# Optimization experiments

Hardware: AMD Instinct MI355X
Metric: run time of the kernel (lower is better)

Reference implementation:

```python
"""Two layers of a hybrid autoregressive decoder trunk (causal everywhere).

Layer 0 (even): pre-RMSNorm -> one combined input projection whose columns are split between
  (A) a multi-scale causal pooling mixer (4 channel groups, trailing windows 2/4/8/16,
      mean minus identity, per-group linear map, per-channel scale) and
  (B) gated DeltaNet linear attention (4 heads of 128, short causal conv on q/k/v,
      per-head data-dependent decay, delta-rule update, chunked WY form + scan over chunks,
      gated per-head RMSNorm output);
  the two outputs are concatenated and mapped by one output projection.
Layer 1 (odd): pre-RMSNorm -> one combined input projection feeding
  (C) native sparse attention (16 query heads of 64, 4 GQA groups) with a compressed-block
      branch, a selected-block branch (top-k blocks gathered per token, shared per group) and
      a sliding-window branch, each with its own K/V, mixed by learned sigmoid gates; ALiBi
      distance penalties on every branch; one output projection.
Every layer then cross-attends (4 heads) into 256 memory tokens and applies a squared-ReLU MLP,
each a pre-RMSNorm residual sub-layer. A final RMSNorm closes the trunk.

Inputs:  x (BATCH, SEQ, D_MODEL), mem (BATCH, 256, D_MODEL), per-layer weights (stacked over layers).
Output:  (BATCH, SEQ, D_MODEL).
"""
import math
import jax
import jax.numpy as jnp
from jax import lax

D_MODEL = 1024
BATCH = 8
SEQ = 4096
DEPTH = 2

MEM_LEN = 256
EPS = 1e-6
NEG_INF = -1e30
FORCE_SCORE = 1e4

POOL_WIDTH = D_MODEL // 2
POOL_WINDOWS = (2, 4, 8, 16)
POOL_GROUPS = len(POOL_WINDOWS)
POOL_GROUP_DIM = POOL_WIDTH // POOL_GROUPS
DN_WIDTH = D_MODEL - POOL_WIDTH
DN_HEAD_DIM = 128
DN_HEADS = DN_WIDTH // DN_HEAD_DIM
DN_CONV = 4
DN_CHUNK = 64
A_SIZES = (POOL_WIDTH, DN_WIDTH, DN_WIDTH, DN_WIDTH, DN_WIDTH, DN_HEADS, DN_HEADS)
IN_A_COLS = POOL_WIDTH + 4 * DN_WIDTH + 2 * DN_HEADS

NSA_HEAD_DIM = 64
NSA_HEADS = D_MODEL // NSA_HEAD_DIM
NSA_GROUPS = 4
NSA_REP = NSA_HEADS // NSA_GROUPS
NSA_KV = NSA_GROUPS * NSA_HEAD_DIM
CMP_LEN = 32
CMP_STRIDE = 16
CMP_HIDDEN = 2 * NSA_HEAD_DIM
SLC_LEN = 64
SLC_TOP = 16
WINDOW = 512
NSA_QBLOCK = 32
C_SIZES = (D_MODEL, NSA_KV, NSA_KV, NSA_KV, NSA_KV, NSA_KV, NSA_KV, 3 * NSA_HEADS)
IN_C_COLS = D_MODEL + 6 * NSA_KV + 3 * NSA_HEADS

XA_HEADS = 4
XA_HEAD_DIM = D_MODEL // XA_HEADS
FF_DIM = 4 * D_MODEL

N_EVEN = (DEPTH + 1) // 2
N_ODD = DEPTH // 2


def rmsnorm(x, g):
    xf = x.astype(jnp.float32)
    y = xf * lax.rsqrt(jnp.mean(xf * xf, axis=-1, keepdims=True) + EPS)
    return (y * g.astype(jnp.float32)).astype(x.dtype)


def l2norm(x):
    return x * lax.rsqrt(jnp.sum(x * x, axis=-1, keepdims=True) + EPS)


def alibi_slopes(n_heads):
    h = jnp.arange(1, n_heads + 1, dtype=jnp.float32)
    return jnp.exp2(-8.0 * h / n_heads)


def split_cols(z, sizes):
    outs, start = [], 0
    for n in sizes:
        outs.append(z[..., start:start + n])
        start += n
    return outs


def causal_depthwise_conv(x, w):
    width, ch = w.shape
    return lax.conv_general_dilated(
        x, w[:, None, :].astype(x.dtype), window_strides=(1,), padding=[(width - 1, 0)],
        dimension_numbers=('NWC', 'WIO', 'NWC'), feature_group_count=ch)


def multiscale_pool(u, pool_w, pool_scale):
    b, s, _ = u.shape
    uf = u.astype(jnp.float32)
    pos1 = jnp.arange(1, s + 1, dtype=jnp.float32)[None, :, None]
    outs = []
    for gi, win in enumerate(POOL_WINDOWS):
        ug = uf[..., gi * POOL_GROUP_DIM:(gi + 1) * POOL_GROUP_DIM]
        csum = jnp.pad(jnp.cumsum(ug, axis=1), ((0, 0), (1, 0), (0, 0)))
        lower = jnp.pad(csum, ((0, 0), (win - 1, 0), (0, 0)))[:, :s]
        mean = (csum[:, 1:] - lower) / jnp.minimum(pos1, float(win))
        outs.append(mean - ug)
    y = jnp.stack(outs, axis=2)
    y = jnp.einsum('bsgc,gcd->bsgd', y, pool_w.astype(jnp.float32)).reshape(b, s, POOL_WIDTH)
    return (y * pool_scale.astype(jnp.float32)).astype(u.dtype)


def gated_delta_rule(q, k, v, beta, log_decay):
    b, h, s, dk = q.shape
    dv = v.shape[-1]
    c = DN_CHUNK
    n = s // c
    q = q * (dk ** -0.5)
    q, k, v = (a.reshape(b, h, n, c, a.shape[-1]) for a in (q, k, v))
    beta = beta.reshape(b, h, n, c)
    gc = jnp.cumsum(log_decay.reshape(b, h, n, c), axis=-1)
    causal = jnp.tril(jnp.ones((c, c), dtype=bool))
    strict = jnp.tril(jnp.ones((c, c), dtype=bool), -1)
    diff = gc[..., :, None] - gc[..., None, :]
    decay_mat = jnp.where(causal, jnp.exp(jnp.where(causal, diff, 0.0)), 0.0)
    kb = k * beta[..., None]
    a_low = jnp.where(strict, jnp.einsum('bhnid,bhnjd->bhnij', kb, k) * decay_mat, 0.0)
    eye = jnp.eye(c, dtype=jnp.float32)
    t_mat = lax.linalg.triangular_solve(eye + a_low, jnp.broadcast_to(eye, a_low.shape),
                                        left_side=True, lower=True, unit_diagonal=True)
    w_c = jnp.matmul(t_mat, kb * jnp.exp(gc)[..., None])
    u_c = jnp.matmul(t_mat, v * beta[..., None])
    attn = jnp.where(causal, jnp.einsum('bhnid,bhnjd->bhnij', q, k) * decay_mat, 0.0)

    def step(state, xs):
        q_i, k_i, w_i, u_i, attn_i, gc_i = xs
        v_new = u_i - jnp.matmul(w_i, state)
        o_i = jnp.matmul(q_i * jnp.exp(gc_i)[..., None], state) + jnp.matmul(attn_i, v_new)
        g_last = gc_i[..., -1]
        k_dec = k_i * jnp.exp(g_last[..., None] - gc_i)[..., None]
        state = state * jnp.exp(g_last)[..., None, None] + jnp.einsum('bhcd,bhce->bhde', k_dec, v_new)
        return state, o_i

    xs = tuple(jnp.moveaxis(a, 2, 0) for a in (q, k, w_c, u_c, attn, gc))
    state0 = jnp.zeros((b, h, dk, dv), jnp.float32)
    _, o = lax.scan(step, state0, xs)
    return jnp.moveaxis(o, 0, 2).reshape(b, h, s, dv)


def gated_deltanet(q, k, v, gate, beta_logit, alpha_logit, conv_w, a_log, dt_bias, o_norm):
    b, s, _ = q.shape
    f32 = jnp.float32
    qkv = jax.nn.silu(causal_depthwise_conv(jnp.concatenate([q, k, v], axis=-1), conv_w))
    qkv = jnp.transpose(qkv.astype(f32).reshape(b, s, 3, DN_HEADS, DN_HEAD_DIM), (2, 0, 3, 1, 4))
    qh, kh, vh = l2norm(qkv[0]), l2norm(qkv[1]), qkv[2]
    beta = jnp.transpose(jax.nn.sigmoid(beta_logit.astype(f32)), (0, 2, 1))
    log_decay = -jnp.exp(a_log.astype(f32)) * jax.nn.softplus(alpha_logit.astype(f32) + dt_bias.astype(f32))
    o = gated_delta_rule(qh, kh, vh, beta, jnp.transpose(log_decay, (0, 2, 1)))
    o = jnp.transpose(o, (0, 2, 1, 3))
    o = rmsnorm(o, o_norm) * jax.nn.silu(gate.astype(f32).reshape(b, s, DN_HEADS, DN_HEAD_DIM))
    return o.reshape(b, s, DN_WIDTH).astype(q.dtype)


def pool_delta_mixer(h, w_in, pool_w, pool_scale, conv_w, a_log, dt_bias, o_norm, w_out):
    z = h @ w_in
    u, q, k, v, gate, beta_l, alpha_l = split_cols(z, A_SIZES)
    y_pool = multiscale_pool(u, pool_w, pool_scale)
    y_dn = gated_deltanet(q, k, v, gate, beta_l, alpha_l, conv_w, a_log, dt_bias, o_norm)
    return jnp.concatenate([y_pool, y_dn], axis=-1) @ w_out


def compress_kv(kv, pe, w1, w2):
    b, s, g, d = kv.shape
    n_str = s // CMP_STRIDE
    per = CMP_LEN // CMP_STRIDE
    n_cmp = n_str - per + 1
    c = kv.reshape(b, n_str, CMP_STRIDE, g, d)
    blocks = jnp.concatenate([c[:, j:j + n_cmp] for j in range(per)], axis=2)
    blocks = blocks + pe[None, None, :, None, :].astype(kv.dtype)
    flat = jnp.transpose(blocks, (0, 1, 3, 2, 4)).reshape(b, n_cmp, g, CMP_LEN * d)
    return jax.nn.silu(flat @ w1) @ w2


def nsa_attention(q, kc, vc, ks, vs, kw, vw, gate_logit, pe_k, w1_k, w2_k, pe_v, w1_v, w2_v):
    b, s, _ = q.shape
    dt = q.dtype
    f32 = jnp.float32
    g_, r_, d_ = NSA_GROUPS, NSA_REP, NSA_HEAD_DIM
    qh = q.reshape(b, s, g_, r_, d_)
    ck = compress_kv(kc.reshape(b, s, g_, d_), pe_k, w1_k, w2_k)
    cv = compress_kv(vc.reshape(b, s, g_, d_), pe_v, w1_v, w2_v)
    n_cmp = ck.shape[1]
    n_slc = s // SLC_LEN
    top_n = min(SLC_TOP, n_slc)
    ks_b = jnp.transpose(ks.reshape(b, n_slc, SLC_LEN, g_, d_), (0, 3, 1, 2, 4))
    vs_b = jnp.transpose(vs.reshape(b, n_slc, SLC_LEN, g_, d_), (0, 3, 1, 2, 4))
    kw_p = jnp.pad(kw.reshape(b, s, g_, d_), ((0, 0), (WINDOW, 0), (0, 0), (0, 0)))
    vw_p = jnp.pad(vw.reshape(b, s, g_, d_), ((0, 0), (WINDOW, 0), (0, 0), (0, 0)))
    gates = jax.nn.sigmoid(gate_logit.astype(f32)).reshape(b, s, g_, r_, 3)
    slopes = alibi_slopes(NSA_HEADS).reshape(g_, r_)
    scale = d_ ** -0.5
    c_lo = jnp.arange(n_cmp) * CMP_STRIDE
    cmp_end = c_lo + CMP_LEN - 1
    s_lo = jnp.arange(n_slc) * SLC_LEN
    overlap = jnp.clip(jnp.minimum(c_lo[:, None] + CMP_LEN, s_lo[None, :] + SLC_LEN)
                       - jnp.maximum(c_lo[:, None], s_lo[None, :]), 0, None).astype(f32) / CMP_LEN
    blk = jnp.arange(n_slc)
    in_blk = jnp.arange(SLC_LEN)
    win_off = jnp.arange(WINDOW + NSA_QBLOCK)
    b_idx = jnp.arange(b)[:, None, None, None]
    g_idx = jnp.arange(g_)[None, :, None, None]

    def one_block(i):
        q0 = i * NSA_QBLOCK
        qb = lax.dynamic_slice_in_dim(qh, q0, NSA_QBLOCK, axis=1)
        t = q0 + jnp.arange(NSA_QBLOCK)
        dist_c = (t[:, None] - cmp_end[None, :]).astype(f32)
        ok_c = dist_c >= 0
        sc = jnp.einsum('bqgrd,bcgd->bgrqc', qb, ck).astype(f32) * scale
        sc = jnp.where(ok_c, sc - slopes[:, :, None, None] * dist_c, NEG_INF)
        p_cmp = jnp.where(jnp.any(ok_c, axis=-1)[:, None], jax.nn.softmax(sc, axis=-1), 0.0)
        o_cmp = jnp.einsum('bgrqc,bcgd->bqgrd', p_cmp.astype(dt), cv)
        imp = jnp.einsum('bgrqc,cn->bgqn', p_cmp, overlap)
        cur = t[:, None] // SLC_LEN
        forced = (blk[None, :] == 0) | (blk[None, :] == cur) | (blk[None, :] == cur - 1)
        causal_blk = blk[None, :] * SLC_LEN <= t[:, None]
        imp = jnp.where(forced, FORCE_SCORE, jnp.where(causal_blk, imp, -1.0))
        _, idx = lax.top_k(imp, top_n)
        kg = ks_b[b_idx, g_idx, idx]
        vg = vs_b[b_idx, g_idx, idx]
        dist_s = (t[None, None, :, None, None] - (idx[..., None] * SLC_LEN + in_blk)).astype(f32)
        ss = jnp.einsum('bqgrd,bgqnld->bgrqnl', qb, kg).astype(f32) * scale
        ss = jnp.where(dist_s[:, :, None] >= 0,
                       ss - slopes[None, :, :, None, None, None] * dist_s[:, :, None], NEG_INF)
        p_slc = jax.nn.softmax(ss.reshape(b, g_, r_, NSA_QBLOCK, -1), axis=-1).reshape(ss.shape)
        o_slc = jnp.einsum('bgrqnl,bgqnld->bqgrd', p_slc.astype(dt), vg)
        kwb = lax.dynamic_slice_in_dim(kw_p, q0, WINDOW + NSA_QBLOCK, axis=1)
        vwb = lax.dynamic_slice_in_dim(vw_p, q0, WINDOW + NSA_QBLOCK, axis=1)
        kpos = q0 - WINDOW + win_off
        dist_w = t[:, None] - kpos[None, :]
        ok_w = (dist_w >= 0) & (dist_w < WINDOW) & (kpos[None, :] >= 0)
        sw = jnp.einsum('bqgrd,bkgd->bgrqk', qb, kwb).astype(f32) * scale
        sw = jnp.where(ok_w, sw - slopes[:, :, None, None] * dist_w.astype(f32), NEG_INF)
        p_win = jax.nn.softmax(sw, axis=-1)
        o_win = jnp.einsum('bgrqk,bkgd->bqgrd', p_win.astype(dt), vwb)
        gb = lax.dynamic_slice_in_dim(gates, q0, NSA_QBLOCK, axis=1)
        o = gb[..., 0:1] * o_cmp + gb[..., 1:2] * o_slc + gb[..., 2:3] * o_win
        return o.reshape(b, NSA_QBLOCK, NSA_HEADS * d_).astype(dt)

    out = lax.map(one_block, jnp.arange(s // NSA_QBLOCK))
    return jnp.moveaxis(out, 0, 1).reshape(b, s, NSA_HEADS * d_)


def nsa_mixer(h, w_in, pe_k, w1_k, w2_k, pe_v, w1_v, w2_v, w_out):
    z = h @ w_in
    q, kc, vc, ks, vs, kw, vw, gl = split_cols(z, C_SIZES)
    return nsa_attention(q, kc, vc, ks, vs, kw, vw, gl, pe_k, w1_k, w2_k, pe_v, w1_v, w2_v) @ w_out


def memory_xattn(h, mem_h, wq, wk, wv, wo):
    b, s, _ = h.shape
    m = mem_h.shape[1]
    q = (h @ wq).reshape(b, s, XA_HEADS, XA_HEAD_DIM)
    k = (mem_h @ wk).reshape(b, m, XA_HEADS, XA_HEAD_DIM)
    v = (mem_h @ wv).reshape(b, m, XA_HEADS, XA_HEAD_DIM)
    sc = jnp.einsum('bshd,bmhd->bhsm', q, k).astype(jnp.float32) * (XA_HEAD_DIM ** -0.5)
    p = jax.nn.softmax(sc, axis=-1).astype(h.dtype)
    o = jnp.einsum('bhsm,bmhd->bshd', p, v).reshape(b, s, D_MODEL)
    return o @ wo


def squared_relu_mlp(h, w1, w2):
    return jnp.square(jax.nn.relu(h @ w1)) @ w2


def setup_inputs(seed: int = 0) -> dict:
    key = jax.random.key(seed)
    keys = iter(jax.random.split(key, 40))
    f32 = jnp.float32

    def dense(shape, fan_in):
        return jax.random.normal(next(keys), shape, f32) * (fan_in ** -0.5)

    def gain(shape):
        return 1.0 + 0.05 * jax.random.normal(next(keys), shape, f32)

    ne, no, dep = N_EVEN, N_ODD, DEPTH
    x = jax.random.normal(next(keys), (BATCH, SEQ, D_MODEL), f32)
    mem = jax.random.normal(next(keys), (BATCH, MEM_LEN, D_MODEL), f32)
    a_ln = gain((ne, D_MODEL))
    a_w_in = dense((ne, D_MODEL, IN_A_COLS), D_MODEL)
    a_pool_w = dense((ne, POOL_GROUPS, POOL_GROUP_DIM, POOL_GROUP_DIM), POOL_GROUP_DIM)
    a_pool_scale = gain((ne, POOL_WIDTH))
    a_conv_w = dense((ne, DN_CONV, 3 * DN_WIDTH), DN_CONV)
    a_a_log = jnp.log(jax.random.uniform(next(keys), (ne, DN_HEADS), f32, 1.0, 16.0))
    dt_init = jnp.exp(jax.random.uniform(next(keys), (ne, DN_HEADS), f32, math.log(1e-3), math.log(1e-1)))
    a_dt_bias = dt_init + jnp.log(-jnp.expm1(-dt_init))
    a_o_norm = gain((ne, DN_HEAD_DIM))
    a_w_out = dense((ne, D_MODEL, D_MODEL), D_MODEL)
    c_ln = gain((no, D_MODEL))
    c_w_in = dense((no, D_MODEL, IN_C_COLS), D_MODEL)
    c_pe_k = 0.1 * jax.random.normal(next(keys), (no, CMP_LEN, NSA_HEAD_DIM), f32)
    c_w1_k = dense((no, CMP_LEN * NSA_HEAD_DIM, CMP_HIDDEN), CMP_LEN * NSA_HEAD_DIM)
    c_w2_k = dense((no, CMP_HIDDEN, NSA_HEAD_DIM), CMP_HIDDEN)
    c_pe_v = 0.1 * jax.random.normal(next(keys), (no, CMP_LEN, NSA_HEAD_DIM), f32)
    c_w1_v = dense((no, CMP_LEN * NSA_HEAD_DIM, CMP_HIDDEN), CMP_LEN * NSA_HEAD_DIM)
    c_w2_v = dense((no, CMP_HIDDEN, NSA_HEAD_DIM), CMP_HIDDEN)
    c_w_out = dense((no, D_MODEL, D_MODEL), D_MODEL)
    xa_ln = gain((dep, D_MODEL))
    xa_mem_ln = gain((dep, D_MODEL))
    xa_wq = dense((dep, D_MODEL, D_MODEL), D_MODEL)
    xa_wk = dense((dep, D_MODEL, D_MODEL), D_MODEL)
    xa_wv = dense((dep, D_MODEL, D_MODEL), D_MODEL)
    xa_wo = dense((dep, D_MODEL, D_MODEL), D_MODEL)
    ff_ln = gain((dep, D_MODEL))
    ff_w1 = dense((dep, D_MODEL, FF_DIM), D_MODEL)
    ff_w2 = dense((dep, FF_DIM, D_MODEL), FF_DIM)
    final_ln = gain((D_MODEL,))
    return {'x': x, 'mem': mem,
            'a_ln': a_ln, 'a_w_in': a_w_in, 'a_pool_w': a_pool_w, 'a_pool_scale': a_pool_scale,
            'a_conv_w': a_conv_w, 'a_a_log': a_a_log, 'a_dt_bias': a_dt_bias, 'a_o_norm': a_o_norm,
            'a_w_out': a_w_out,
            'c_ln': c_ln, 'c_w_in': c_w_in, 'c_pe_k': c_pe_k, 'c_w1_k': c_w1_k, 'c_w2_k': c_w2_k,
            'c_pe_v': c_pe_v, 'c_w1_v': c_w1_v, 'c_w2_v': c_w2_v, 'c_w_out': c_w_out,
            'xa_ln': xa_ln, 'xa_mem_ln': xa_mem_ln, 'xa_wq': xa_wq, 'xa_wk': xa_wk, 'xa_wv': xa_wv,
            'xa_wo': xa_wo,
            'ff_ln': ff_ln, 'ff_w1': ff_w1, 'ff_w2': ff_w2, 'final_ln': final_ln}


def reference(x, mem,
              a_ln, a_w_in, a_pool_w, a_pool_scale, a_conv_w, a_a_log, a_dt_bias, a_o_norm, a_w_out,
              c_ln, c_w_in, c_pe_k, c_w1_k, c_w2_k, c_pe_v, c_w1_v, c_w2_v, c_w_out,
              xa_ln, xa_mem_ln, xa_wq, xa_wk, xa_wv, xa_wo,
              ff_ln, ff_w1, ff_w2, final_ln):
    for l in range(DEPTH):
        i = l // 2
        if l % 2 == 0:
            x = x + pool_delta_mixer(rmsnorm(x, a_ln[i]), a_w_in[i], a_pool_w[i], a_pool_scale[i],
                                     a_conv_w[i], a_a_log[i], a_dt_bias[i], a_o_norm[i], a_w_out[i])
        else:
            x = x + nsa_mixer(rmsnorm(x, c_ln[i]), c_w_in[i], c_pe_k[i], c_w1_k[i], c_w2_k[i],
                              c_pe_v[i], c_w1_v[i], c_w2_v[i], c_w_out[i])
        x = x + memory_xattn(rmsnorm(x, xa_ln[l]), rmsnorm(mem, xa_mem_ln[l]),
                             xa_wq[l], xa_wk[l], xa_wv[l], xa_wo[l])
        x = x + squared_relu_mlp(rmsnorm(x, ff_ln[l]), ff_w1[l], ff_w2[l])
    return rmsnorm(x, final_ln)
```

## Files before the change

kernel.hip:

```cpp
#include <hip/hip_runtime.h>
#include <hip/hip_cooperative_groups.h>
#include <cstdio>
#include <cstdint>
namespace cg = cooperative_groups;
namespace pg8 {
#define PG8_LAS __attribute__((address_space(3)))
typedef unsigned short bf16_t;
typedef short bf16x8 __attribute__((ext_vector_type(8)));
typedef float f32x4 __attribute__((ext_vector_type(4)));
typedef unsigned u32x4 __attribute__((ext_vector_type(4)));
constexpr int BM = 256, BK = 64, HALF = 128, HTB = HALF * BK * 2  , STAGE_BYTES = 8 * HTB, NXCD = 8, WGM = 8;

__host__ __device__ __forceinline__ int lds_byte(int r, int c) { const int st = (r >> 4) * 2 + (c >> 5), rr = r & 15, cc = c & 31, ob = rr * 64 + cc * 2; return st * 1024 + (ob ^ (((ob >> 9) & 1) << 5)); }
__host__ __device__ __forceinline__ void stage_rc(int b, int& R, int& C) { const int st = b / 1024, sb = b % 1024, swz = sb ^ (((sb >> 9) & 1) << 5); R = (st >> 1) * 16 + swz / 64; C = (st & 1) * 32 + (swz % 64) / 2; }
__host__ __device__ __forceinline__ int perm32(int rho) { const int n = rho >> 4, i = rho & 15; return 8 * (i >> 2) + 4 * n + (i & 3); }

struct Unit { int pm, pn, ui, kind; };
struct Gemm { const bf16_t* A; const bf16_t* Bt; int M, N, K; const bf16_t* A2 = nullptr; const bf16_t* Bt2 = nullptr; };

struct StaticOrder {
    int nM, nN, nwg, G, c;
    __host__ __device__ void init(int M, int N, int G_, int c_) { nM = M / BM; nN = N / BM; nwg = nM * nN; G = G_; c = c_; }
    __host__ __device__ bool next(int i, Unit& u) const {
        const long L = (long)i * G + c; if (L >= nwg) return false;
        int wgid = (int)L; { const int q = nwg / NXCD, r = nwg % NXCD, xcd = wgid % NXCD, off = wgid / NXCD; wgid = (xcd < r ? xcd * (q + 1) : r * (q + 1) + (xcd - r) * q) + off; }
        const int nig = WGM * nN, gid = wgid / nig, fm = gid * WGM, gsz = (nM - fm) < WGM ? (nM - fm) : WGM;
        u.pm = fm + ((wgid % nig) % gsz); u.pn = (wgid % nig) / gsz; u.ui = i; u.kind = 0; return true;
    }
    __device__ __forceinline__ void a_ready(const Unit&) const {}
    __device__ __forceinline__ void done(const Unit&) const {}
};
__device__ __forceinline__ unsigned cvt_pk_bf16(float lo, float hi) { unsigned r; asm volatile("v_cvt_pk_bf16_f32 %0, %1, %2" : "=v"(r) : "v"(lo), "v"(hi)); return r; }
typedef float f32x2 __attribute__((ext_vector_type(2)));
typedef float f32x2 __attribute__((ext_vector_type(2)));
template <class Epi, class Sched, bool ALIGN_EPI = false, bool SP2 = false>
__device__ __forceinline__ void gemm_phase(PG8_LAS unsigned char* lds, const Gemm g, const Sched& S, const Epi& E) {
    int tid_l = threadIdx.x; asm volatile("" : "+v"(tid_l));
    const int tid = tid_l, wid = __builtin_amdgcn_readfirstlane(tid >> 6), lane = tid & 63, wr = wid >> 2, wc = wid & 3, fr = lane & 15, fq = lane >> 4;
    const int K = g.K, nt = K / BK;
    unsigned voffA[2], voffB[2];
#pragma unroll
    for (int i = 0; i < 2; ++i) { int R, C; stage_rc(tid * 16 + i * 8192, R, C); const int Rb = Epi::PERM ? ((R & ~31) + perm32(R & 31)) : R;
        voffA[i] = (unsigned)(R * K + C) * 2u; voffB[i] = (unsigned)(Rb * K + C) * 2u; }
    const size_t kstep = (size_t)(BK * 2);
    const size_t hstep = (size_t)HALF * K * 2;
    const size_t tstep = 2 * hstep;
    const unsigned ldsw = (unsigned)wid * 1024u;
    const int aoff = lds_byte(wr * 64 + fr, fq * 8), boff = lds_byte(wc * 32 + fr, fq * 8);
#define PG8_SA(b, h) (((b) * 2 + (h)) * HTB)
#define PG8_SB(b, h) ((4 + (b) * 2 + (h)) * HTB)
#define PG8_STAGE(bufoff, gbase, voff) do { _Pragma("unroll") for (int _i = 0; _i < 2; ++_i) \
        __builtin_amdgcn_global_load_lds((const unsigned*)((const char*)(gbase) + (voff)[_i]), (PG8_LAS unsigned*)(lds + (bufoff) + ldsw + _i * 8192), 16, 0, 0); } while (0)
#define PG8_LDA(dst, b, h) do { _Pragma("unroll") for (int m = 0; m < 4; ++m) _Pragma("unroll") for (int k = 0; k < 2; ++k) dst[m][k] = *(const PG8_LAS bf16x8*)(lds + PG8_SA(b, h) + aoff + m * 2048 + k * 1024); } while (0)
#define PG8_LDB(dst, b, h) do { _Pragma("unroll") for (int n = 0; n < 2; ++n) _Pragma("unroll") for (int k = 0; k < 2; ++k) dst[n][k] = *(const PG8_LAS bf16x8*)(lds + PG8_SB(b, h) + boff + n * 2048 + k * 1024); } while (0)
#define PG8_MMA(ai, bj, At, Bt) do { __builtin_amdgcn_s_setprio(1); _Pragma("unroll") for (int m = 0; m < 4; ++m) _Pragma("unroll") for (int n = 0; n < 2; ++n) _Pragma("unroll") for (int k = 0; k < 2; ++k) \
        acc[ai][bj][m][n] = __builtin_amdgcn_mfma_f32_16x16x32_bf16(Bt[n][k], At[m][k], acc[ai][bj][m][n], 0, 0, 0); __builtin_amdgcn_s_setprio(0); } while (0)
#define PG8_WAIT_V(n) asm volatile("s_waitcnt vmcnt(" #n ")" ::: "memory")
#define PG8_WAIT_L(n) asm volatile("s_waitcnt lgkmcnt(" #n ")" ::: "memory")
#define PG8_BAR __builtin_amdgcn_s_barrier()
#define PG8_SCHED __builtin_amdgcn_sched_barrier(0)
    Unit cur, nxt; int ui = 0;
    if (!S.next(0, cur)) return;
    f32x4 acc[2][2][4][2];
#pragma unroll
    for (int a = 0; a < 2; ++a)
#pragma unroll
        for (int b = 0; b < 2; ++b)
#pragma unroll
            for (int m = 0; m < 4; ++m)
#pragma unroll
                for (int n = 0; n < 2; ++n) acc[a][b][m][n] = (f32x4){0.f, 0.f, 0.f, 0.f};
    bf16x8 At[4][2], B0[2][2], B1[2][2];
    const char* cA = (const char*)(cur.kind ? g.A2 : g.A) + (size_t)cur.pm * tstep; const char* cB = (const char*)(cur.kind ? g.Bt2 : g.Bt) + (size_t)cur.pn * tstep;
    S.a_ready(cur);
    if constexpr (SP2) {
        PG8_STAGE(PG8_SB(0, 0), cB, voffB); PG8_STAGE(PG8_SB(0, 1), cB + hstep, voffB); PG8_STAGE(PG8_SA(0, 0), cA, voffA); PG8_STAGE(PG8_SA(0, 1), cA + hstep, voffA);
        if (wr == 1) PG8_BAR;
        PG8_WAIT_V(2); PG8_BAR;
        PG8_STAGE(PG8_SB(1, 0), cB + kstep, voffB); PG8_STAGE(PG8_SA(1, 0), cA + kstep, voffA); PG8_STAGE(PG8_SB(1, 1), cB + hstep + kstep, voffB);
        PG8_WAIT_V(6); PG8_BAR;
    } else {
        PG8_STAGE(PG8_SB(0, 0), cB, voffB); PG8_STAGE(PG8_SA(0, 0), cA, voffA); PG8_STAGE(PG8_SB(0, 1), cB + hstep, voffB); PG8_STAGE(PG8_SA(0, 1), cA + hstep, voffA);
        if (wr == 1) PG8_BAR;
        PG8_WAIT_V(4); PG8_BAR;
        PG8_STAGE(PG8_SB(1, 0), cB + kstep, voffB); PG8_STAGE(PG8_SA(1, 0), cA + kstep, voffA); PG8_STAGE(PG8_SB(1, 1), cB + hstep + kstep, voffB);
        PG8_WAIT_V(6); PG8_BAR;
    }
    for (;;) {
        const bool has_next = S.next(ui + 1, nxt);
        const char* nA = has_next ? (const char*)(nxt.kind ? g.A2 : g.A) + (size_t)nxt.pm * tstep : cA; const char* nB = has_next ? (const char*)(nxt.kind ? g.Bt2 : g.Bt) + (size_t)nxt.pn * tstep : cB;
        for (int t = 0; t < nt; t += 2) {
            const bool last = (t == nt - 2);
            const char* a1 = cA + (size_t)(t + 1) * kstep;
            const char* a2 = last ? nA : cA + (size_t)(t + 2) * kstep; const char* b2 = last ? nB : cB + (size_t)(t + 2) * kstep;
            const char* a3 = a2 + kstep; const char* b3 = b2 + kstep;
            if (last && has_next) S.a_ready(nxt);
            if constexpr (SP2) {
            PG8_LDB(B0, 0, 0); PG8_LDB(B1, 0, 1); PG8_SCHED; PG8_LDA(At, 0, 0); PG8_STAGE(PG8_SA(1, 1), a1 + hstep, voffA);
            PG8_WAIT_V(8); PG8_WAIT_L(0); PG8_BAR; PG8_MMA(0, 0, At, B0); PG8_MMA(0, 1, At, B1); PG8_BAR; PG8_SCHED;
            PG8_LDA(At, 0, 1); PG8_STAGE(PG8_SB(0, 0), b2, voffB); PG8_STAGE(PG8_SB(0, 1), b2 + hstep, voffB); PG8_STAGE(PG8_SA(0, 0), a2, voffA);
            PG8_WAIT_V(8); PG8_WAIT_L(0); PG8_BAR; PG8_MMA(1, 0, At, B0); PG8_MMA(1, 1, At, B1); PG8_BAR; PG8_SCHED;
            PG8_LDB(B0, 1, 0); PG8_LDB(B1, 1, 1); PG8_SCHED; PG8_LDA(At, 1, 0); PG8_STAGE(PG8_SA(0, 1), a2 + hstep, voffA);
            PG8_WAIT_V(8); PG8_WAIT_L(0); PG8_BAR; PG8_MMA(0, 0, At, B0); PG8_MMA(0, 1, At, B1); PG8_BAR; PG8_SCHED;
            PG8_LDA(At, 1, 1); PG8_STAGE(PG8_SB(1, 0), b3, voffB); PG8_STAGE(PG8_SB(1, 1), b3 + hstep, voffB); PG8_STAGE(PG8_SA(1, 0), a3, voffA);
            PG8_WAIT_V(8); PG8_WAIT_L(0); PG8_BAR; PG8_MMA(1, 0, At, B0); PG8_MMA(1, 1, At, B1); PG8_BAR; PG8_SCHED;
            } else {
            PG8_LDB(B0, 0, 0); PG8_SCHED; PG8_LDA(At, 0, 0); PG8_STAGE(PG8_SA(1, 1), a1 + hstep, voffA);
            PG8_WAIT_L(8); PG8_BAR; PG8_WAIT_L(0); PG8_MMA(0, 0, At, B0); PG8_BAR; PG8_SCHED;
            PG8_LDB(B1, 0, 1); PG8_STAGE(PG8_SB(0, 0), b2, voffB);
            PG8_BAR; PG8_WAIT_L(0); PG8_MMA(0, 1, At, B1); PG8_BAR;
            PG8_LDA(At, 0, 1); PG8_STAGE(PG8_SA(0, 0), a2, voffA);
            PG8_BAR; PG8_WAIT_L(0); PG8_MMA(1, 0, At, B0); PG8_BAR; PG8_SCHED;
            PG8_STAGE(PG8_SB(0, 1), b2 + hstep, voffB);
            PG8_WAIT_V(6); PG8_BAR; PG8_MMA(1, 1, At, B1); PG8_BAR;
            PG8_LDB(B0, 1, 0); PG8_SCHED; PG8_LDA(At, 1, 0); PG8_STAGE(PG8_SA(0, 1), a2 + hstep, voffA);
            PG8_WAIT_L(8); PG8_BAR; PG8_WAIT_L(0); PG8_MMA(0, 0, At, B0); PG8_BAR; PG8_SCHED;
            PG8_LDB(B1, 1, 1); PG8_STAGE(PG8_SB(1, 0), b3, voffB);
            PG8_BAR; PG8_WAIT_L(0); PG8_MMA(0, 1, At, B1); PG8_BAR;
            PG8_LDA(At, 1, 1); PG8_STAGE(PG8_SA(1, 0), a3, voffA);
            PG8_BAR; PG8_WAIT_L(0); PG8_MMA(1, 0, At, B0); PG8_BAR; PG8_SCHED;
            PG8_STAGE(PG8_SB(1, 1), b3 + hstep, voffB);
            PG8_WAIT_V(6); PG8_BAR; PG8_MMA(1, 1, At, B1); PG8_BAR;
            }
        }
        if constexpr (ALIGN_EPI) { if (wr == 0) PG8_BAR; }
        if constexpr (!Epi::AFTER_DRAIN) { E(acc, cur, wr, wc, fr, fq); S.done(cur); }
        if (!has_next) break;
#pragma unroll
        for (int a = 0; a < 2; ++a)
#pragma unroll
            for (int b = 0; b < 2; ++b)
#pragma unroll
                for (int m = 0; m < 4; ++m)
#pragma unroll
                    for (int n = 0; n < 2; ++n) acc[a][b][m][n] = (f32x4){0.f, 0.f, 0.f, 0.f};
        cur = nxt; cA = nA; cB = nB; ++ui;
        if constexpr (ALIGN_EPI) { if (wr == 1) PG8_BAR; }
    }
    PG8_WAIT_V(0);
    if constexpr (!ALIGN_EPI) { if (wr == 0) PG8_BAR; }
    PG8_BAR;
    if constexpr (Epi::AFTER_DRAIN) { E.fused(acc, cur, wr, wc, fr, fq, lds, wid, lane); S.done(cur); }
#undef PG8_SA
#undef PG8_SB
#undef PG8_STAGE
#undef PG8_LDA
#undef PG8_LDB
#undef PG8_MMA
#undef PG8_WAIT_V
#undef PG8_WAIT_L
#undef PG8_BAR
#undef PG8_SCHED
}
}
namespace pg8 {
struct DualOrder {
    StaticOrder s1, s2; int G, c;
    __host__ __device__ void init(int M1, int N1, int M2, int N2, int G_, int c_) { s1.init(M1, N1, 1, 0); s2.init(M2, N2, 1, 0); G = G_; c = c_; }
    __host__ __device__ bool next(int i, Unit& u) const {
        const long L = (long)i * G + c; if (L >= s1.nwg + s2.nwg) return false;
        if (L < s1.nwg) { s1.next((int)L, u); u.kind = 0; } else { s2.next((int)(L - s1.nwg), u); u.kind = 1; }
        u.ui = i; return true;
    }
    __device__ __forceinline__ void a_ready(const Unit&) const {}
    __device__ __forceinline__ void done(const Unit&) const {}
};
__device__ __forceinline__ float row_rstd(const float* ss, int row) {
    const f32x4* p = (const f32x4*)(ss + (size_t)row * 16);
    const f32x4 a = p[0], b = p[1], c = p[2], d = p[3];
    const float s = (((a[0] + a[1]) + (a[2] + a[3])) + ((b[0] + b[1]) + (b[2] + b[3]))) + (((c[0] + c[1]) + (c[2] + c[3])) + ((d[0] + d[1]) + (d[2] + d[3])));
    return rsqrtf(s * (1.0f / 1024.0f) + 1e-6f);
}
__device__ __forceinline__ u32x4 pack8(f32x4 v0, f32x4 v1) { u32x4 w; w.x = cvt_pk_bf16(v0[0], v0[1]); w.y = cvt_pk_bf16(v0[2], v0[3]); w.z = cvt_pk_bf16(v1[0], v1[1]); w.w = cvt_pk_bf16(v1[2], v1[3]); return w; }

template <int ACT  > struct EpiBf {
    static constexpr bool PERM = true, AFTER_DRAIN = false;
    bf16_t* O; int ldc; const PG8_LAS float* rs; float mul;
    __device__ __forceinline__ void operator()(const f32x4 (&acc)[2][2][4][2], const Unit& u, int wr, int wc, int fr, int fq) const {
        const int row0 = u.pm * BM + wr * 64 + fr, col0 = u.pn * BM + wc * 32 + 8 * fq;
#pragma unroll
        for (int ai = 0; ai < 2; ++ai)
#pragma unroll
            for (int m = 0; m < 4; ++m) { const int row = row0 + ai * HALF + m * 16; const float sc = rs ? mul * rs[256 * u.ui + ai * HALF + wr * 64 + m * 16 + fr] : mul; bf16_t* rowp = O + (size_t)row * ldc + col0;
#pragma unroll
                for (int bj = 0; bj < 2; ++bj) { f32x4 v0 = acc[ai][bj][m][0] * sc, v1 = acc[ai][bj][m][1] * sc;
                    if (ACT == 1) {
#pragma unroll
                        for (int j = 0; j < 4; ++j) { const float a = fmaxf(v0[j], 0.f), b = fmaxf(v1[j], 0.f); v0[j] = a * a; v1[j] = b * b; } }
                    *(u32x4*)(rowp + bj * HALF) = pack8(v0, v1); } }
    }
};
struct EpiF32 {
    static constexpr bool PERM = true, AFTER_DRAIN = false;
    float* C; int ldc;
    __device__ __forceinline__ void operator()(const f32x4 (&acc)[2][2][4][2], const Unit& u, int wr, int wc, int fr, int fq) const {
        const int row0 = u.pm * BM + wr * 64 + fr, col0 = u.pn * BM + wc * 32 + 8 * fq;
#pragma unroll
        for (int ai = 0; ai < 2; ++ai)
#pragma unroll
            for (int m = 0; m < 4; ++m) { float* rowp = C + (size_t)(row0 + ai * HALF + m * 16) * ldc + col0;
#pragma unroll
                for (int bj = 0; bj < 2; ++bj) { *(f32x4*)(rowp + bj * HALF) = acc[ai][bj][m][0]; *(f32x4*)(rowp + bj * HALF + 4) = acc[ai][bj][m][1]; } }
    }
};
template <bool F32RES> struct EpiRes {
    static constexpr bool PERM = true, AFTER_DRAIN = false;
    bf16_t* xh; float* ssout; const float* r32;
    __device__ __forceinline__ void operator()(const f32x4 (&acc)[2][2][4][2], const Unit& u, int wr, int wc, int fr, int fq) const {
        const int row0 = u.pm * BM + wr * 64 + fr, col0 = u.pn * BM + wc * 32 + 8 * fq;
#pragma unroll
        for (int ai = 0; ai < 2; ++ai) {
            u32x4 pre[4][2]; f32x4 pf[4][2][2];
#pragma unroll
            for (int m = 0; m < 4; ++m)
#pragma unroll
                for (int bj = 0; bj < 2; ++bj) { const size_t off = (size_t)(row0 + ai * HALF + m * 16) * 1024 + col0 + bj * HALF;
                    if (F32RES) { pf[m][bj][0] = *(const f32x4*)(r32 + off); pf[m][bj][1] = *(const f32x4*)(r32 + off + 4); } else pre[m][bj] = *(const u32x4*)(xh + off); }
            asm volatile("" ::: "memory"); __builtin_amdgcn_sched_barrier(0);
#pragma unroll
            for (int m = 0; m < 4; ++m) { const int row = row0 + ai * HALF + m * 16; float q = 0.f;
#pragma unroll
                for (int bj = 0; bj < 2; ++bj) { const size_t off = (size_t)row * 1024 + col0 + bj * HALF; f32x4 r0, r1;
                    if (F32RES) { r0 = pf[m][bj][0]; r1 = pf[m][bj][1]; }
                    else { const u32x4 p = pre[m][bj];
                        r0 = (f32x4){__uint_as_float(p.x << 16), __uint_as_float(p.x & 0xffff0000u), __uint_as_float(p.y << 16), __uint_as_float(p.y & 0xffff0000u)};
                        r1 = (f32x4){__uint_as_float(p.z << 16), __uint_as_float(p.z & 0xffff0000u), __uint_as_float(p.w << 16), __uint_as_float(p.w & 0xffff0000u)}; }
                    const f32x4 v0 = acc[ai][bj][m][0] + r0, v1 = acc[ai][bj][m][1] + r1;
                    q += ((v0[0] * v0[0] + v0[1] * v0[1]) + (v0[2] * v0[2] + v0[3] * v0[3])) + ((v1[0] * v1[0] + v1[1] * v1[1]) + (v1[2] * v1[2] + v1[3] * v1[3]));
                    *(u32x4*)(xh + off) = pack8(v0, v1); }
                q += __shfl_xor(q, 16); q += __shfl_xor(q, 32);
                if (fq == 0) ssout[(size_t)row * 16 + u.pn * 4 + wc] = q; }
            asm volatile("" ::: "memory"); __builtin_amdgcn_sched_barrier(0); }
    }
};
struct EpiInA {
    static constexpr bool PERM = true, AFTER_DRAIN = false;
    bf16_t* z; float* ba; const PG8_LAS float* rs;
    __device__ __forceinline__ void operator()(const f32x4 (&acc)[2][2][4][2], const Unit& u, int wr, int wc, int fr, int fq) const {
        const int row0 = u.pm * BM + wr * 64 + fr, col0 = u.pn * BM + wc * 32 + 8 * fq;
#pragma unroll
        for (int ai = 0; ai < 2; ++ai)
#pragma unroll
            for (int m = 0; m < 4; ++m) { const int row = row0 + ai * HALF + m * 16; const float sc = rs[256 * u.ui + ai * HALF + wr * 64 + m * 16 + fr];
                if (u.pn < 10) { bf16_t* rowp = z + (size_t)row * 2560 + col0;
#pragma unroll
                    for (int bj = 0; bj < 2; ++bj) *(u32x4*)(rowp + bj * HALF) = pack8(acc[ai][bj][m][0] * sc, acc[ai][bj][m][1] * sc);
                } else if (wc == 0 && fq == 0) { *(f32x4*)(ba + (size_t)row * 8) = acc[ai][0][m][0] * sc; *(f32x4*)(ba + (size_t)row * 8 + 4) = acc[ai][0][m][1] * sc; } }
    }
};
struct EpiInC {
    static constexpr bool PERM = true, AFTER_DRAIN = false;
    bf16_t* q; bf16_t* kv; float* gates; const PG8_LAS float* rs;
    __device__ __forceinline__ void operator()(const f32x4 (&acc)[2][2][4][2], const Unit& u, int wr, int wc, int fr, int fq) const {
        const int row0 = u.pm * BM + wr * 64 + fr, col0 = u.pn * BM + wc * 32 + 8 * fq;
#pragma unroll
        for (int ai = 0; ai < 2; ++ai)
#pragma unroll
            for (int m = 0; m < 4; ++m) { const int row = row0 + ai * HALF + m * 16; const float sc = rs[256 * u.ui + ai * HALF + wr * 64 + m * 16 + fr];
                if (u.pn < 4) { bf16_t* rowp = q + (size_t)row * 1024 + col0; const float sq = sc * 0.18033688011112042f;
#pragma unroll
                    for (int bj = 0; bj < 2; ++bj) *(u32x4*)(rowp + bj * HALF) = pack8(acc[ai][bj][m][0] * sq, acc[ai][bj][m][1] * sq);
                } else if (u.pn < 10) { const int b = row >> 12, s = row & 4095;
#pragma unroll
                    for (int bj = 0; bj < 2; ++bj) { const int cp = col0 + bj * HALF - 1024, kind = cp >> 8, g = (cp >> 6) & 3, d = cp & 63;
                        *(u32x4*)(kv + (size_t)kind * ((size_t)32768 * 256) + ((size_t)((b * 4 + g) * 4096 + s)) * 64 + d) = pack8(acc[ai][bj][m][0] * sc, acc[ai][bj][m][1] * sc); }
                } else { const int cl = wc * 32 + 8 * fq; if (cl < 48) { *(f32x4*)(gates + (size_t)row * 48 + cl) = acc[ai][0][m][0] * sc; *(f32x4*)(gates + (size_t)row * 48 + cl + 4) = acc[ai][0][m][1] * sc; } } }
    }
};
template <class E0, class E1> struct EpiDual {
    static constexpr bool PERM = true, AFTER_DRAIN = false;
    E0 e0; E1 e1;
    __device__ __forceinline__ void operator()(const f32x4 (&acc)[2][2][4][2], const Unit& u, int wr, int wc, int fr, int fq) const { if (u.kind) e1(acc, u, wr, wc, fr, fq); else e0(acc, u, wr, wc, fr, fq); }
};
}
#define LAS __attribute__((address_space(3)))
typedef unsigned short bf16;
typedef float f32x4 __attribute__((ext_vector_type(4)));
typedef unsigned v4u __attribute__((ext_vector_type(4)));
typedef unsigned v2u __attribute__((ext_vector_type(2)));
typedef short bf16x8 __attribute__((ext_vector_type(8)));
typedef float f32x16 __attribute__((ext_vector_type(16)));
typedef short v4i16 __attribute__((ext_vector_type(4)));
typedef float f32x2_t __attribute__((ext_vector_type(2))); typedef __bf16 bf16x2_t __attribute__((ext_vector_type(2)));
__device__ __forceinline__ unsigned cvtpk(float lo, float hi) { f32x2_t v = {lo, hi}; bf16x2_t b = __builtin_convertvector(v, bf16x2_t); return __builtin_bit_cast(unsigned, b); }

constexpr int NWAVES = 8, NTHR = 512;
constexpr int T = 32768, SEQ = 4096, DM = 1024, FF = 4096;
constexpr int LDS_BYTES = 147456;
constexpr float EPS = 1e-6f;

enum { I_X = 0, I_MEM, I_A_LN, I_A_WIN, I_A_POOLW, I_A_POOLS, I_A_CONV, I_A_ALOG, I_A_DTB, I_A_ONORM, I_A_WOUT,
       I_C_LN, I_C_WIN, I_C_PEK, I_C_W1K, I_C_W2K, I_C_PEV, I_C_W1V, I_C_W2V, I_C_WOUT,
       I_XA_LN, I_XA_MLN, I_XA_WQ, I_XA_WK, I_XA_WV, I_XA_WO, I_FF_LN, I_FF_W1, I_FF_W2, I_FLN, N_IN };

constexpr size_t MiB = (size_t)1 << 20;
constexpr size_t WS_AIN = 0, WS_AOUT = 6 * MiB, WS_CIN = 8 * MiB, WS_COUT = 14 * MiB, WS_XQ = 16 * MiB, WS_XKV = 20 * MiB, WS_XO = 28 * MiB;
constexpr size_t WS_F1 = 32 * MiB, WS_F2 = 48 * MiB, WS_CMPK = 64 * MiB, WS_CMPV = 64 * MiB + 512 * 1024, WS_CBIAS = 65 * MiB;
constexpr size_t WS_MEMH = 66 * MiB, WS_MEMKV = 74 * MiB, WS_SS = 90 * MiB, WS_BA = 92 * MiB, WS_GATES = 93 * MiB, WS_CK = 99 * MiB, WS_CV = 100 * MiB;
constexpr size_t WS_P01K = 101 * MiB, WS_P01V = 109 * MiB, WS_POOLW = 117 * MiB;
constexpr size_t WS_Z = 120 * MiB, WS_Y = 280 * MiB, WS_QXA = 344 * MiB, WS_XH = 408 * MiB, WS_HMID = 120 * MiB, WS_END = 489 * MiB;
constexpr size_t KV_KIND = (size_t)T * 256;

struct Params { const float* in[N_IN]; float* out; unsigned char* ws; int ph_lo, ph_hi; };

__device__ __forceinline__ float bf2f(unsigned v) { return __uint_as_float(v << 16); }
__device__ __forceinline__ unsigned f2bf(float f) { unsigned u = __float_as_uint(f); return (u + 0x7fffu + ((u >> 16) & 1u)) >> 16; }
__device__ __forceinline__ unsigned pk2(float lo, float hi) { return f2bf(lo) | (f2bf(hi) << 16); }
__device__ __forceinline__ float wave_sum(float v) {
#pragma unroll
    for (int o = 1; o < 64; o <<= 1) v += __shfl_xor(v, o);
    return v;
}
__device__ __forceinline__ float wave_max(float v) {
#pragma unroll
    for (int o = 1; o < 64; o <<= 1) v = fmaxf(v, __shfl_xor(v, o));
    return v;
}
__device__ __forceinline__ float silu_f(float x) { return x / (1.f + __expf(-x)); }
__device__ __forceinline__ float sigmoid_f(float x) { return 1.f / (1.f + __expf(-x)); }
#define LDS_WAIT() asm volatile("s_waitcnt lgkmcnt(0)" ::: "memory")

__device__ __forceinline__ void transpose_item(const float* W, int K, int N, int ld, const float* gain, bf16* WT, int row_off, LAS float* scr, int item, int lane) {
    const int nblk = N / 32, kb = item / nblk, nb = item % nblk, k0 = 64 * kb, n0 = 32 * nb;
#pragma unroll
    for (int i = 0; i < 8; ++i) { const int kk = 8 * i + (lane >> 3), nn = (lane & 7) * 4; f32x4 v = *(const f32x4*)(W + (size_t)(k0 + kk) * ld + n0 + nn); if (gain) v = v * gain[k0 + kk];
        scr[kk * 33 + nn] = v.x; scr[kk * 33 + nn + 1] = v.y; scr[kk * 33 + nn + 2] = v.z; scr[kk * 33 + nn + 3] = v.w; }
    LDS_WAIT();
    const int c = lane & 7;
#pragma unroll
    for (int j = 0; j < 4; ++j) { const int n = (lane >> 3) + 8 * j; const LAS float* s = scr + (8 * c) * 33 + n;
        v4u o; o.x = pk2(s[0 * 33], s[1 * 33]); o.y = pk2(s[2 * 33], s[3 * 33]); o.z = pk2(s[4 * 33], s[5 * 33]); o.w = pk2(s[6 * 33], s[7 * 33]);
        *(v4u*)(WT + (size_t)(row_off + n0 + n) * K + k0 + 8 * c) = o; }
    LDS_WAIT();
}
#define TJOB(W_, K_, N_, LD_, G_, WT_, RO_) { const int ni_ = ((K_) / 64) * ((N_) / 32); if (r < ni_) { transpose_item((W_), (K_), (N_), (LD_), (G_), (WT_), (RO_), scr, r, lane); continue; } r -= ni_; }

__device__ __forceinline__ void phase_prologue(const Params& P, LAS unsigned char* lds) {
    int tid_l = threadIdx.x; asm volatile("" : "+v"(tid_l)); const int tid = tid_l, lane = tid & 63, wave = tid >> 6;
    constexpr int NSMALL = 32; const bool small_role = (int)blockIdx.x >= (int)gridDim.x - NSMALL;
    const int gw = small_role ? 0x40000000 : (int)blockIdx.x * NWAVES + wave, NGW = ((int)gridDim.x - NSMALL) * NWAVES;
    unsigned char* ws = P.ws;
    LAS float* scr = (LAS float*)(lds + wave * 16384);
    constexpr int NITEMS = 1280 + 512 + 1280 + 512 + 4 * 512 + 512 + 2048 + 2048 + 4 * 64;
    for (int it = gw; it < NITEMS; it += NGW) {
        int r = it;
        TJOB(P.in[I_A_WIN], 1024, 2560, 2568, P.in[I_A_LN], (bf16*)(ws + WS_AIN), 0)
        TJOB(P.in[I_A_WOUT], 1024, 1024, 1024, nullptr, (bf16*)(ws + WS_AOUT), 0)
        TJOB(P.in[I_C_WIN], 1024, 2560, 2608, P.in[I_C_LN], (bf16*)(ws + WS_CIN), 0)
        TJOB(P.in[I_XA_WQ], 1024, 1024, 1024, P.in[I_XA_LN], (bf16*)(ws + WS_XQ), 0)
        TJOB(P.in[I_XA_WK], 1024, 1024, 1024, P.in[I_XA_MLN], (bf16*)(ws + WS_XKV), 0)
        TJOB(P.in[I_XA_WV], 1024, 1024, 1024, P.in[I_XA_MLN], (bf16*)(ws + WS_XKV), 1024)
        TJOB(P.in[I_XA_WK] + 1048576, 1024, 1024, 1024, P.in[I_XA_MLN] + 1024, (bf16*)(ws + WS_XKV) + 2097152, 0)
        TJOB(P.in[I_XA_WV] + 1048576, 1024, 1024, 1024, P.in[I_XA_MLN] + 1024, (bf16*)(ws + WS_XKV) + 2097152, 1024)
        TJOB(P.in[I_XA_WO], 1024, 1024, 1024, nullptr, (bf16*)(ws + WS_XO), 0)
        TJOB(P.in[I_FF_W1], 1024, 4096, 4096, P.in[I_FF_LN], (bf16*)(ws + WS_F1), 0)
        TJOB(P.in[I_FF_W2], 4096, 1024, 1024, nullptr, (bf16*)(ws + WS_F2), 0)
        TJOB(P.in[I_C_W1K], 1024, 128, 128, nullptr, (bf16*)(ws + WS_CMPK), 0)
        TJOB(P.in[I_C_W1K] + 131072, 1024, 128, 128, nullptr, (bf16*)(ws + WS_CMPK), 128)
        TJOB(P.in[I_C_W1V], 1024, 128, 128, nullptr, (bf16*)(ws + WS_CMPV), 0)
        TJOB(P.in[I_C_W1V] + 131072, 1024, 128, 128, nullptr, (bf16*)(ws + WS_CMPV), 128)
    }
    const int gt = small_role ? ((int)blockIdx.x - ((int)gridDim.x - NSMALL)) * NTHR + tid : 0x40000000, NGT = NSMALL * NTHR; const int gws = gt >> 6;
    for (int i = gt; i < 56 * 1024; i += NGT) { const int j = i >> 10, kk = i & 1023;
        if (j < 8) ((bf16*)(ws + WS_AIN))[(size_t)(2560 + j) * 1024 + kk] = (bf16)f2bf(P.in[I_A_LN][kk] * P.in[I_A_WIN][(size_t)kk * 2568 + 2560 + j]);
        else ((bf16*)(ws + WS_CIN))[(size_t)(2560 + j - 8) * 1024 + kk] = (bf16)f2bf(P.in[I_C_LN][kk] * P.in[I_C_WIN][(size_t)kk * 2608 + 2560 + j - 8]); }
    for (int i = gt; i < (248 + 208) * 128; i += NGT) { const int row = i >> 7, pc = i & 127; const v4u z4 = {0u, 0u, 0u, 0u};
        if (row < 248) *(v4u*)((bf16*)(ws + WS_AIN) + (size_t)(2568 + row) * 1024 + pc * 8) = z4; else *(v4u*)((bf16*)(ws + WS_CIN) + (size_t)(2608 + row - 248) * 1024 + pc * 8) = z4; }
    for (int i = gt; i < 4 * 128 * 128; i += NGT) { const int g = i >> 14, d = (i >> 7) & 127, c = i & 127; ((bf16*)(ws + WS_POOLW))[i] = (bf16)f2bf(P.in[I_A_POOLW][(size_t)g * 16384 + c * 128 + d] * P.in[I_A_POOLS][g * 128 + d]); }
    if (gws < 256) { const int n = gws & 127; const float* pe = gws < 128 ? P.in[I_C_PEK] : P.in[I_C_PEV]; const float* w1 = gws < 128 ? P.in[I_C_W1K] : P.in[I_C_W1V];
        float s = 0.f;
#pragma unroll 8
        for (int j = 0; j < 32; ++j) { const int i = lane + 64 * j; s += pe[i] * w1[(size_t)i * 128 + n]; }
        s = wave_sum(s); if (lane == 0) ((float*)(ws + WS_CBIAS))[gws] = s; }
    { bf16* xh = (bf16*)(ws + WS_XH); float* ss = (float*)(ws + WS_SS);
      for (int m0 = gw; m0 < T; m0 += 4 * NGW) { f32x4 v[4][4];
#pragma unroll
          for (int u = 0; u < 4; ++u) { const int m = m0 + u * NGW; if (m < T) { const f32x4* xr = (const f32x4*)(P.in[I_X] + (size_t)m * DM) + lane;
#pragma unroll
                  for (int j = 0; j < 4; ++j) v[u][j] = xr[64 * j]; } }
#pragma unroll
          for (int u = 0; u < 4; ++u) { const int m = m0 + u * NGW; if (m >= T) break; float s = 0.f;
#pragma unroll
              for (int j = 0; j < 4; ++j) s += (v[u][j].x * v[u][j].x + v[u][j].y * v[u][j].y) + (v[u][j].z * v[u][j].z + v[u][j].w * v[u][j].w);
              s = wave_sum(s);
              v2u* o8 = (v2u*)(xh + (size_t)m * DM) + lane;
#pragma unroll
              for (int j = 0; j < 4; ++j) { v2u w; w.x = pk2(v[u][j].x, v[u][j].y); w.y = pk2(v[u][j].z, v[u][j].w); o8[64 * j] = w; }
              if (lane < 16) ss[(size_t)m * 16 + lane] = lane == 0 ? s : 0.f; } } }
    { bf16* mh = (bf16*)(ws + WS_MEMH);
      for (int m = gw; m < 2048; m += NGW) { const f32x4* xr = (const f32x4*)(P.in[I_MEM] + (size_t)m * DM) + lane; f32x4 v[4]; float s = 0.f;
#pragma unroll
          for (int j = 0; j < 4; ++j) { v[j] = xr[64 * j]; s += (v[j].x * v[j].x + v[j].y * v[j].y) + (v[j].z * v[j].z + v[j].w * v[j].w); }
          const float rs = rsqrtf(wave_sum(s) * (1.f / DM) + EPS);
          v2u* o8 = (v2u*)(mh + (size_t)m * DM) + lane;
#pragma unroll
          for (int j = 0; j < 4; ++j) { v2u w; w.x = pk2(v[j].x * rs, v[j].y * rs); w.y = pk2(v[j].z * rs, v[j].w * rs); o8[64 * j] = w; } } }
}

__device__ __forceinline__ void phase_conv_late(const Params& P, LAS unsigned char* lds, int gw, int NGW) {
    const int tid = threadIdx.x, lane = tid & 63, wave = tid >> 6; unsigned char* ws = P.ws;
    LAS float* scr = (LAS float*)(lds + wave * 16384);
    constexpr int NITEMS = 512 + 512 + 512 + 2048 + 2048;
    for (int it = gw; it < NITEMS; it += NGW) {
        int r = it;
        TJOB(P.in[I_C_WOUT], 1024, 1024, 1024, nullptr, (bf16*)(ws + WS_COUT), 0)
        TJOB(P.in[I_XA_WQ] + 1048576, 1024, 1024, 1024, P.in[I_XA_LN] + 1024, (bf16*)(ws + WS_XQ) + 1048576, 0)
        TJOB(P.in[I_XA_WO] + 1048576, 1024, 1024, 1024, nullptr, (bf16*)(ws + WS_XO) + 1048576, 0)
        TJOB(P.in[I_FF_W1] + 4194304, 1024, 4096, 4096, P.in[I_FF_LN] + 1024, (bf16*)(ws + WS_F1) + 4194304, 0)
        TJOB(P.in[I_FF_W2] + 4194304, 4096, 1024, 1024, nullptr, (bf16*)(ws + WS_F2) + 4194304, 0)
    }
}
__device__ __forceinline__ void phase_gates(const Params& P, LAS unsigned char* lds, int gw, int NGW) {
    const int tid = threadIdx.x, lane = tid & 63; unsigned char* ws = P.ws;
    const bf16* wg = (const bf16*)(ws + WS_CIN) + (size_t)2560 * 1024; const bf16* xh = (const bf16*)(ws + WS_XH); const float* ss = (const float*)(ws + WS_SS); float* gates = (float*)(ws + WS_GATES);
    for (int p = tid; p < 48 * 128; p += NTHR) *(LAS v4u*)(lds + p * 16) = *(const v4u*)(wg + (size_t)p * 8);
    __syncthreads();
    for (int rg = gw; rg < T / 16; rg += NGW) { const int t0 = rg * 16;
        f32x4 acc[3] = {{0.f, 0.f, 0.f, 0.f}, {0.f, 0.f, 0.f, 0.f}, {0.f, 0.f, 0.f, 0.f}};
        const bf16* ap = xh + (size_t)(t0 + (lane & 15)) * DM + 8 * (lane >> 4); LAS const unsigned char* bp = lds + (lane & 15) * 2048 + (lane >> 4) * 16;
#pragma unroll 4
        for (int ks = 0; ks < 32; ++ks) { const bf16x8 a = *(const bf16x8*)(ap + 32 * ks);
#pragma unroll
            for (int ct = 0; ct < 3; ++ct) acc[ct] = __builtin_amdgcn_mfma_f32_16x16x32_bf16(a, *(const LAS bf16x8*)(bp + ct * 32768 + ks * 64), acc[ct], 0, 0, 0); }
#pragma unroll
        for (int r = 0; r < 4; ++r) { const int t = t0 + 4 * (lane >> 4) + r; const float rs = pg8::row_rstd(ss, t);
#pragma unroll
            for (int ct = 0; ct < 3; ++ct) gates[(size_t)t * 48 + ct * 16 + (lane & 15)] = acc[ct][r] * rs; } }
    __syncthreads();
}
__device__ __forceinline__ void phase_final(const Params& P) {
    const int tid = threadIdx.x, lane = tid & 63, wave = tid >> 6;
    const int gw = blockIdx.x * NWAVES + wave, NGW = gridDim.x * NWAVES;
    const float* ss = (const float*)(P.ws + WS_SS); const bf16* xh = (const bf16*)(P.ws + WS_XH);
    for (int m = gw; m < T; m += NGW) { f32x4* orow = (f32x4*)(P.out + (size_t)m * DM); const f32x4* gr = (const f32x4*)P.in[I_FLN];
        const float rs = pg8::row_rstd(ss, m);
#pragma unroll
        for (int j = 0; j < 2; ++j) { const v4u p = *(const v4u*)(xh + (size_t)m * DM + (j * 64 + lane) * 8); const f32x4 g0 = gr[(j * 64 + lane) * 2], g1 = gr[(j * 64 + lane) * 2 + 1];
            orow[(j * 64 + lane) * 2] = (f32x4){bf2f(p.x & 0xffff) * rs * g0.x, bf2f(p.x >> 16) * rs * g0.y, bf2f(p.y & 0xffff) * rs * g0.z, bf2f(p.y >> 16) * rs * g0.w};
            orow[(j * 64 + lane) * 2 + 1] = (f32x4){bf2f(p.z & 0xffff) * rs * g1.x, bf2f(p.z >> 16) * rs * g1.y, bf2f(p.w & 0xffff) * rs * g1.z, bf2f(p.w >> 16) * rs * g1.w}; } }
}
__device__ __forceinline__ void phase_pool(const Params& P, LAS unsigned char* lds) {
    int tid_l = threadIdx.x; asm volatile("" : "+v"(tid_l)); const int tid = tid_l, lane = tid & 63, wave = tid >> 6; const int g = blockIdx.x & 3, win = 2 << g;
    const bf16* z = (const bf16*)(P.ws + WS_Z); bf16* y = (bf16*)(P.ws + WS_Y);
    LAS unsigned short* ur = (LAS unsigned short*)lds;
    LAS unsigned char* yp = lds + 20480;
    const int nt = wave & 3, mt = wave >> 2, q = lane & 31, h = lane >> 5;
    bf16x8 bfr[8];
    { const bf16* bt = (const bf16*)(P.ws + WS_POOLW) + (size_t)g * 16384 + (size_t)(nt * 32 + q) * 128 + 8 * h;
#pragma unroll
      for (int ks = 0; ks < 8; ++ks) bfr[ks] = *(const bf16x8*)(bt + 16 * ks); }
    v4u pre[3];
#define POOL_LOAD(it_) { const int t0_ = ((it_) >> 2) * 64, s0_ = t0_ & (SEQ - 1); _Pragma("unroll") for (int j = 0; j < 3; ++j) { const int p = tid + 512 * j, row = p >> 4, pc = p & 15; pre[j] = (v4u){0u, 0u, 0u, 0u}; \
        if (p < 79 * 16 && s0_ + row - 15 >= 0) pre[j] = *(const v4u*)(z + (size_t)(t0_ + row - 15) * 2560 + g * 128 + pc * 8); } }
    int it = blockIdx.x; if (it < 2048) POOL_LOAD(it)
    for (; it < 2048; it += gridDim.x) { const int t0 = (it >> 2) * 64, s0 = t0 & (SEQ - 1);
#pragma unroll
        for (int j = 0; j < 3; ++j) { const int p = tid + 512 * j; if (p < 79 * 16) *(LAS v4u*)(lds + (p >> 4) * 256 + (p & 15) * 16) = pre[j]; }
        __syncthreads();
        if (it + (int)gridDim.x < 2048) POOL_LOAD(it + (int)gridDim.x)
        { const int c = tid & 127, tq = tid >> 7; float sum = 0.f;
          for (int j = 1; j < win; ++j) sum += bf2f(ur[(tq * 16 + 15 - j) * 128 + c]);
#pragma unroll 4
          for (int i = 0; i < 16; ++i) { const int tl = tq * 16 + i, s = s0 + tl; const float u = bf2f(ur[(tl + 15) * 128 + c]); sum += u;
              const float cnt = (float)((s + 1 < win) ? s + 1 : win);
              *(LAS unsigned short*)(yp + tl * 272 + c * 2) = (unsigned short)f2bf(sum / cnt - u);
              sum -= bf2f(ur[(tl + 16 - win) * 128 + c]); } }
        __syncthreads();
        { f32x16 acc;
#pragma unroll
          for (int r = 0; r < 16; ++r) acc[r] = 0.f;
          LAS const unsigned char* ap = yp + (mt * 32 + q) * 272 + h * 16;
#pragma unroll
          for (int ks = 0; ks < 8; ++ks) acc = __builtin_amdgcn_mfma_f32_32x32x16_bf16(bfr[ks], *(const LAS bf16x8*)(ap + ks * 32), acc, 0, 0, 0);
          bf16* yo = y + (size_t)(t0 + mt * 32 + q) * DM + g * 128 + nt * 32 + 4 * h;
#pragma unroll
          for (int a = 0; a < 4; ++a) { v2u w; w.x = cvtpk(acc[4 * a], acc[4 * a + 1]); w.y = cvtpk(acc[4 * a + 2], acc[4 * a + 3]); *(v2u*)(yo + 8 * a) = w; } }
    }
#undef POOL_LOAD
    __syncthreads();
}
__device__ __forceinline__ void dn_naive_item(const Params& P, LAS unsigned char* lds, int item) {
    int tid_l = threadIdx.x; asm volatile("" : "+v"(tid_l)); const int tid = tid_l, lane = tid & 63, wave = tid >> 6; const int b = item >> 2, h = item & 3;
    const bf16* z = (const bf16*)(P.ws + WS_Z); bf16* y = (bf16*)(P.ws + WS_Y); const float* ba = (const float*)(P.ws + WS_BA);
    LAS float* qs = (LAS float*)lds; LAS float* ks = qs + 8192; LAS float* vs = ks + 8192; LAS float* ot = vs + 8192; LAS float* bet = ot + 8192; LAS float* egs = bet + 64;
    const float* cw = P.in[I_A_CONV];
    const float a_exp = __expf(P.in[I_A_ALOG][h]), dtb = P.in[I_A_DTB][h];
    float Sreg[32];
#pragma unroll
    for (int i = 0; i < 32; ++i) Sreg[i] = 0.f;
    const int kq = tid & 3, dv = tid >> 2;
    for (int n = 0; n < 64; ++n) {
        const int sb = n * 64; const size_t rb = (size_t)b * SEQ;
        for (int idx = tid; idx < 64 * 384; idx += NTHR) { const int tl = idx / 384, cc = idx % 384, part = cc >> 7, d = cc & 127; const int ch = part * 512 + h * 128 + d, s = sb + tl; float a = 0.f;
#pragma unroll
            for (int kk = 0; kk < 4; ++kk) { const int sp = s - 3 + kk; if (sp >= 0) a += cw[kk * 1536 + ch] * bf2f(z[(rb + sp) * 2560 + 512 + ch]); }
            qs[part * 8192 + tl * 128 + d] = silu_f(a); }
        if (tid < 64) { const size_t t = rb + sb + tid; const float bl = ba[t * 8 + h], al = ba[t * 8 + 4 + h] + dtb; const float sp = al > 20.f ? al : log1pf(__expf(al));
            bet[tid] = sigmoid_f(bl); egs[tid] = __expf(-a_exp * sp); }
        __syncthreads();
        for (int r = wave * 16; r < wave * 16 + 16; ++r) { LAS float* row = qs + (r >> 6) * 8192 + (r & 63) * 128; const float a = row[lane], c2 = row[lane + 64];
            const float sc = rsqrtf(wave_sum(a * a + c2 * c2) + EPS); row[lane] = a * sc; row[lane + 64] = c2 * sc; }
        __syncthreads();
        for (int tl = 0; tl < 64; ++tl) {
            float kr[32], kS = 0.f;
#pragma unroll
            for (int i = 0; i < 8; ++i) { const f32x4 v = *(const LAS f32x4*)(ks + tl * 128 + kq * 32 + 4 * i); kr[4 * i] = v.x; kr[4 * i + 1] = v.y; kr[4 * i + 2] = v.z; kr[4 * i + 3] = v.w; }
#pragma unroll
            for (int i = 0; i < 32; ++i) kS += kr[i] * Sreg[i];
            kS += __shfl_xor(kS, 1); kS += __shfl_xor(kS, 2);
            const float e = egs[tl], cf = bet[tl] * (vs[tl * 128 + dv] - e * kS);
            float o = 0.f;
#pragma unroll
            for (int i = 0; i < 8; ++i) { const f32x4 qv = *(const LAS f32x4*)(qs + tl * 128 + kq * 32 + 4 * i);
                Sreg[4 * i] = e * Sreg[4 * i] + kr[4 * i] * cf; Sreg[4 * i + 1] = e * Sreg[4 * i + 1] + kr[4 * i + 1] * cf; Sreg[4 * i + 2] = e * Sreg[4 * i + 2] + kr[4 * i + 2] * cf; Sreg[4 * i + 3] = e * Sreg[4 * i + 3] + kr[4 * i + 3] * cf;
                o += (qv.x * Sreg[4 * i] + qv.y * Sreg[4 * i + 1]) + (qv.z * Sreg[4 * i + 2] + qv.w * Sreg[4 * i + 3]); }
            o += __shfl_xor(o, 1); o += __shfl_xor(o, 2);
            if (kq == 0) ot[tl * 128 + dv] = o * 0.08838834764831845f;
        }
        __syncthreads();
        for (int tl = wave * 8; tl < wave * 8 + 8; ++tl) { const float a = ot[tl * 128 + lane], c2 = ot[tl * 128 + lane + 64]; const float rs = rsqrtf(wave_sum(a * a + c2 * c2) * (1.f / 128.f) + EPS);
            const size_t t = rb + sb + tl; const float g0 = bf2f(z[t * 2560 + 2048 + h * 128 + lane]), g1 = bf2f(z[t * 2560 + 2048 + h * 128 + lane + 64]);
            y[t * DM + 512 + h * 128 + lane] = (bf16)f2bf(a * rs * P.in[I_A_ONORM][lane] * silu_f(g0));
            y[t * DM + 512 + h * 128 + lane + 64] = (bf16)f2bf(c2 * rs * P.in[I_A_ONORM][lane + 64] * silu_f(g1)); }
        __syncthreads();
    }
}

__device__ __forceinline__ void phase_xatt_naive(const Params& P, LAS unsigned char* lds, int l) {
    int tid_l = threadIdx.x; asm volatile("" : "+v"(tid_l)); const int tid = tid_l, lane = tid & 63, wave = tid >> 6;
    const int gw = blockIdx.x * NWAVES + wave, NGW = gridDim.x * NWAVES;
    const bf16* qx = (const bf16*)(P.ws + WS_QXA); const bf16* kv = (const bf16*)(P.ws + WS_MEMKV) + (size_t)l * 2048 * 2048; bf16* y = (bf16*)(P.ws + WS_Y);
    LAS float* qf = (LAS float*)(lds + wave * 8192); LAS float* pw = qf + 1024;
    for (int t = gw; t < T; t += NGW) { const int b = t >> 12;
        { const v4u a = *(const v4u*)(qx + (size_t)t * DM + lane * 16), c = *(const v4u*)(qx + (size_t)t * DM + lane * 16 + 8); LAS float* d = qf + lane * 16;
          d[0] = bf2f(a.x & 0xffff); d[1] = bf2f(a.x >> 16); d[2] = bf2f(a.y & 0xffff); d[3] = bf2f(a.y >> 16); d[4] = bf2f(a.z & 0xffff); d[5] = bf2f(a.z >> 16); d[6] = bf2f(a.w & 0xffff); d[7] = bf2f(a.w >> 16);
          d[8] = bf2f(c.x & 0xffff); d[9] = bf2f(c.x >> 16); d[10] = bf2f(c.y & 0xffff); d[11] = bf2f(c.y >> 16); d[12] = bf2f(c.z & 0xffff); d[13] = bf2f(c.z >> 16); d[14] = bf2f(c.w & 0xffff); d[15] = bf2f(c.w >> 16); }
        LDS_WAIT();
        for (int hh = 0; hh < 4; ++hh) { float sc[4];
#pragma unroll
            for (int i = 0; i < 4; ++i) { const bf16* kr = kv + (size_t)(b * 256 + lane + 64 * i) * 2048 + hh * 256; float s = 0.f;
                for (int c8 = 0; c8 < 32; ++c8) { const v4u kk = *(const v4u*)(kr + c8 * 8); const f32x4 q0 = *(const LAS f32x4*)(qf + hh * 256 + c8 * 8), q1 = *(const LAS f32x4*)(qf + hh * 256 + c8 * 8 + 4);
                    s += (q0.x * bf2f(kk.x & 0xffff) + q0.y * bf2f(kk.x >> 16)) + (q0.z * bf2f(kk.y & 0xffff) + q0.w * bf2f(kk.y >> 16)) + (q1.x * bf2f(kk.z & 0xffff) + q1.y * bf2f(kk.z >> 16)) + (q1.z * bf2f(kk.w & 0xffff) + q1.w * bf2f(kk.w >> 16)); }
                sc[i] = s * 0.0625f; }
            const float mx = wave_max(fmaxf(fmaxf(sc[0], sc[1]), fmaxf(sc[2], sc[3])));
            float ps = 0.f;
#pragma unroll
            for (int i = 0; i < 4; ++i) { sc[i] = __expf(sc[i] - mx); ps += sc[i]; }
            const float inv = 1.f / wave_sum(ps);
#pragma unroll
            for (int i = 0; i < 4; ++i) pw[lane + 64 * i] = sc[i] * inv;
            LDS_WAIT();
            float o0 = 0.f, o1 = 0.f, o2 = 0.f, o3 = 0.f; const bf16* vb = kv + (size_t)(b * 256) * 2048 + 1024 + hh * 256 + lane * 4;
            for (int j = 0; j < 256; ++j) { const v2u vv = *(const v2u*)(vb + (size_t)j * 2048); const float p = pw[j];
                o0 += p * bf2f(vv.x & 0xffff); o1 += p * bf2f(vv.x >> 16); o2 += p * bf2f(vv.y & 0xffff); o3 += p * bf2f(vv.y >> 16); }
            v2u w; w.x = pk2(o0, o1); w.y = pk2(o2, o3); *(v2u*)(y + (size_t)t * DM + hh * 256 + lane * 4) = w;
            LDS_WAIT();
        }
    }
}

__device__ __forceinline__ void cmpfin_bg(const Params& P, LAS unsigned char* lds, int kvs, int bg) {
    const int tid = threadIdx.x, lane = tid & 63, wave = tid >> 6, q = lane & 31, h = lane >> 5;
    const float* p01 = (const float*)(P.ws + (kvs ? WS_P01V : WS_P01K)) + (size_t)bg * 256 * 256; const float* bias = (const float*)(P.ws + WS_CBIAS) + kvs * 128; const float* w2 = P.in[kvs ? I_C_W2V : I_C_W2K];
    bf16* outp = (bf16*)(P.ws + (kvs ? WS_CV : WS_CK)) + (size_t)bg * 256 * 64;
    LAS unsigned char* Hb = lds;
    LAS unsigned char* Wt = lds + 69632;
    for (int p = tid; p < 256 * 16; p += NTHR) { const int c = p >> 4, j0 = (p & 15) * 8; v4u w = {0u, 0u, 0u, 0u};
        if (c < 255) { const f32x4 a0 = *(const f32x4*)(p01 + (size_t)c * 256 + j0), a1 = *(const f32x4*)(p01 + (size_t)c * 256 + j0 + 4), b0 = *(const f32x4*)(p01 + (size_t)(c + 1) * 256 + 128 + j0), b1 = *(const f32x4*)(p01 + (size_t)(c + 1) * 256 + 128 + j0 + 4);
            const f32x4 c0 = *(const f32x4*)(bias + j0), c1 = *(const f32x4*)(bias + j0 + 4);
            w.x = cvtpk(silu_f(a0.x + b0.x + c0.x), silu_f(a0.y + b0.y + c0.y)); w.y = cvtpk(silu_f(a0.z + b0.z + c0.z), silu_f(a0.w + b0.w + c0.w));
            w.z = cvtpk(silu_f(a1.x + b1.x + c1.x), silu_f(a1.y + b1.y + c1.y)); w.w = cvtpk(silu_f(a1.z + b1.z + c1.z), silu_f(a1.w + b1.w + c1.w)); }
        *(LAS v4u*)(Hb + c * 272 + j0 * 2) = w; }
    for (int p = tid; p < 128 * 64; p += NTHR) { const int j = p >> 6, d = p & 63; *(LAS unsigned short*)(Wt + d * 272 + j * 2) = (unsigned short)f2bf(w2[p]); }
    __syncthreads();
#pragma unroll
    for (int dt = 0; dt < 2; ++dt) { f32x16 acc;
#pragma unroll
        for (int r = 0; r < 16; ++r) acc[r] = 0.f;
#pragma unroll
        for (int ks = 0; ks < 8; ++ks) acc = __builtin_amdgcn_mfma_f32_32x32x16_bf16(*(const LAS bf16x8*)(Wt + (dt * 32 + q) * 272 + ks * 32 + h * 16), *(const LAS bf16x8*)(Hb + (wave * 32 + q) * 272 + ks * 32 + h * 16), acc, 0, 0, 0);
        const int c = wave * 32 + q;
        if (c < 255) {
#pragma unroll
            for (int a = 0; a < 4; ++a) { v2u w; w.x = cvtpk(acc[4 * a], acc[4 * a + 1]); w.y = cvtpk(acc[4 * a + 2], acc[4 * a + 3]); *(v2u*)(outp + (size_t)c * 64 + dt * 32 + 8 * a + 4 * h) = w; } } }
    __syncthreads();
}
__device__ __forceinline__ void dot4(const bf16* kr, const LAS float* qf, float (&s)[4]) {
    s[0] = s[1] = s[2] = s[3] = 0.f;
#pragma unroll
    for (int c8 = 0; c8 < 8; ++c8) { const v4u kk = *(const v4u*)(kr + c8 * 8);
        const float k0 = bf2f(kk.x & 0xffff), k1 = bf2f(kk.x >> 16), k2 = bf2f(kk.y & 0xffff), k3 = bf2f(kk.y >> 16), k4 = bf2f(kk.z & 0xffff), k5 = bf2f(kk.z >> 16), k6 = bf2f(kk.w & 0xffff), k7 = bf2f(kk.w >> 16);
#pragma unroll
        for (int r = 0; r < 4; ++r) { const f32x4 q0 = *(const LAS f32x4*)(qf + r * 64 + c8 * 8), q1 = *(const LAS f32x4*)(qf + r * 64 + c8 * 8 + 4);
            s[r] += ((q0.x * k0 + q0.y * k1) + (q0.z * k2 + q0.w * k3)) + ((q1.x * k4 + q1.y * k5) + (q1.z * k6 + q1.w * k7)); } }
}
__device__ __forceinline__ void phase_nsa_naive(const Params& P, LAS unsigned char* lds) {
    int tid_l = threadIdx.x; asm volatile("" : "+v"(tid_l)); const int tid = tid_l, lane = tid & 63, wave = tid >> 6;
    const int gw = blockIdx.x * NWAVES + wave, NGW = gridDim.x * NWAVES;
    const bf16* qb = (const bf16*)(P.ws + WS_Z); const bf16* kvb = qb + (size_t)T * 1024;
    const bf16* ck = (const bf16*)(P.ws + WS_CK); const bf16* cv = (const bf16*)(P.ws + WS_CV);
    const float* gates = (const float*)(P.ws + WS_GATES); bf16* y = (bf16*)(P.ws + WS_Y);
    LAS float* qf = (LAS float*)(lds + wave * 8192); LAS float* pc = qf + 256; LAS float* ps = pc + 1024;
    for (int it = gw; it < 4 * T; it += NGW) {
        const int t = it & 4095, g = (it >> 12) & 3, b = it >> 14; const size_t tg = (size_t)b * SEQ + t; const int bg = b * 4 + g;
        float slope[4];
#pragma unroll
        for (int r = 0; r < 4; ++r) slope[r] = exp2f(-0.5f * (float)(g * 4 + r + 1));
#pragma unroll
        for (int r = 0; r < 4; ++r) qf[r * 64 + lane] = bf2f(qb[tg * 1024 + g * 256 + r * 64 + lane]);
        LDS_WAIT();
        const int ncv = t >= 31 ? ((t - 31) >> 4) + 1 : 0;
#pragma unroll 1
        for (int cc = 0; cc < 4; ++cc) { const int c = lane + 64 * cc; float s[4] = {0.f, 0.f, 0.f, 0.f};
            if (cc * 64 < ncv) dot4(ck + ((size_t)bg * 256 + c) * 64, qf, s);
#pragma unroll
            for (int r = 0; r < 4; ++r) pc[r * 256 + c] = c < ncv ? s[r] * 0.125f - slope[r] * (float)(t - (16 * c + 31)) : -INFINITY; }
        LDS_WAIT();
#pragma unroll 1
        for (int r = 0; r < 4; ++r) { float v0 = pc[r * 256 + lane], v1 = pc[r * 256 + lane + 64], v2 = pc[r * 256 + lane + 128], v3 = pc[r * 256 + lane + 192];
            const float mx = wave_max(fmaxf(fmaxf(v0, v1), fmaxf(v2, v3)));
            v0 = lane < ncv ? __expf(v0 - mx) : 0.f; v1 = lane + 64 < ncv ? __expf(v1 - mx) : 0.f; v2 = lane + 128 < ncv ? __expf(v2 - mx) : 0.f; v3 = lane + 192 < ncv ? __expf(v3 - mx) : 0.f;
            const float sm = wave_sum((v0 + v1) + (v2 + v3)); const float inv = ncv > 0 ? 1.f / sm : 0.f;
            pc[r * 256 + lane] = v0 * inv; pc[r * 256 + lane + 64] = v1 * inv; pc[r * 256 + lane + 128] = v2 * inv; pc[r * 256 + lane + 192] = v3 * inv; }
        LDS_WAIT();
        float osum[4];
        { float ocmp[4] = {0.f, 0.f, 0.f, 0.f};
          const bf16* cvp = cv + (size_t)bg * 256 * 64 + lane;
#pragma unroll 2
          for (int c = 0; c < ncv; ++c) { const float v = bf2f(cvp[c * 64]);
#pragma unroll
              for (int r = 0; r < 4; ++r) ocmp[r] += pc[r * 256 + c] * v; }
#pragma unroll
          for (int r = 0; r < 4; ++r) osum[r] = sigmoid_f(gates[tg * 48 + (g * 4 + r) * 3]) * ocmp[r]; }
        unsigned long long mask;
        { const int n = lane, cur = t >> 6; float imp = 0.f;
#pragma unroll
          for (int r = 0; r < 4; ++r) { const f32x4 v = *(const LAS f32x4*)(pc + r * 256 + 4 * n); imp += v.x + v.y + v.z + 0.5f * v.w; if (n > 0) imp += 0.5f * pc[r * 256 + 4 * n - 1]; }
          const bool forced = (n == 0) || (n == cur) || (n == cur - 1);
          const float val = forced ? 1e4f : (n <= cur ? imp : -1.f);
          int rank = 0;
#pragma unroll 4
          for (int m = 0; m < 64; ++m) { const float vm = __shfl(val, m); rank += (vm > val || (vm == val && m < n)) ? 1 : 0; }
          mask = __ballot(rank < 16 && n <= cur); }
#pragma unroll 1
        for (int br = 0; br < 2; ++br) {
            const bf16* kp = kvb + (size_t)(br == 0 ? 2 : 4) * KV_KIND + (size_t)bg * SEQ * 64; const bf16* vp = kvb + (size_t)(br == 0 ? 3 : 5) * KV_KIND + (size_t)bg * SEQ * 64;
            float m_[4] = {-INFINITY, -INFINITY, -INFINITY, -INFINITY}, l_[4] = {0.f, 0.f, 0.f, 0.f}, acc[4] = {0.f, 0.f, 0.f, 0.f};
            const int jlo = br == 0 ? 0 : (t >= 511 ? t - 511 : 0);
            unsigned long long todo = br == 0 ? mask : 0ull; int j0 = jlo & ~63;
#pragma unroll 1
            for (;;) {
                if (br == 0) { if (!todo) break; j0 = (__ffsll((long long)todo) - 1) * 64; todo &= todo - 1; } else { if (j0 > t) break; }
                const int j = j0 + lane; const bool valid = j >= jlo && j <= t;
                float s[4]; dot4(kp + (size_t)j * 64, qf, s);
#pragma unroll
                for (int r = 0; r < 4; ++r) { const float sv = valid ? s[r] * 0.125f - slope[r] * (float)(t - j) : -INFINITY; const float mn = fmaxf(m_[r], wave_max(sv));
                    const float p = valid ? __expf(sv - mn) : 0.f; const float f = __expf(m_[r] - mn); l_[r] = l_[r] * f + wave_sum(p); acc[r] *= f; m_[r] = mn; ps[r * 64 + lane] = p; }
                LDS_WAIT();
                const bf16* vr = vp + (size_t)j0 * 64 + lane;
#pragma unroll 2
                for (int jj = 0; jj < 64; jj += 4) { const float v0 = bf2f(vr[jj * 64]), v1 = bf2f(vr[(jj + 1) * 64]), v2 = bf2f(vr[(jj + 2) * 64]), v3 = bf2f(vr[(jj + 3) * 64]);
#pragma unroll
                    for (int r = 0; r < 4; ++r) { const f32x4 pv = *(const LAS f32x4*)(ps + r * 64 + jj); acc[r] += (pv.x * v0 + pv.y * v1) + (pv.z * v2 + pv.w * v3); } }
                LDS_WAIT();
                if (br == 1) j0 += 64;
            }
#pragma unroll
            for (int r = 0; r < 4; ++r) osum[r] += sigmoid_f(gates[tg * 48 + (g * 4 + r) * 3 + 1 + br]) * (acc[r] / l_[r]);
        }
#pragma unroll
        for (int r = 0; r < 4; ++r) y[tg * DM + g * 256 + r * 64 + lane] = (bf16)f2bf(osum[r]);
        LDS_WAIT();
    }
}
constexpr int NSA_KB = 0, NSA_VB = 18432, NSA_IMPA = 34816, NSA_IMPB = 51200, NSA_MASK = 67584, NSA_UNI = 68096;
constexpr float LOG2E_F = 1.4426950408889634f;

__device__ __forceinline__ float quad_sum(float x) {
    x += __int_as_float(__builtin_amdgcn_update_dpp(0, __float_as_int(x), 0xB1, 0xF, 0xF, true));
    x += __int_as_float(__builtin_amdgcn_update_dpp(0, __float_as_int(x), 0x4E, 0xF, 0xF, true));
    return x;
}
__device__ __forceinline__ void nsa_qk(f32x16& p0, f32x16& p1, LAS const unsigned char* kb, const bf16x8 (&qf)[4], int q, int h, const f32x16& init) {
    p0 = init; p1 = init;
#pragma unroll
    for (int ks = 0; ks < 4; ++ks) { const bf16x8 a0 = *(const LAS bf16x8*)(kb + q * 144 + ks * 32 + h * 16), a1 = *(const LAS bf16x8*)(kb + (q + 32) * 144 + ks * 32 + h * 16);
        p0 = __builtin_amdgcn_mfma_f32_32x32x16_bf16(a0, qf[ks], p0, 0, 0, 0); p1 = __builtin_amdgcn_mfma_f32_32x32x16_bf16(a1, qf[ks], p1, 0, 0, 0); }
}
template <bool CHECK> __device__ __forceinline__ void nsa_bias(f32x16& p0, f32x16& p1, float basef, float slopeK, float cst, float klo, float khi, int h) {
    const float C = 1.f; const float i0 = basef + 4.f * (float)h; const float t0v = fmaf(slopeK, i0, cst);
#pragma unroll
    for (int r = 0; r < 16; ++r) { const float off = (float)((r & 3) + 8 * (r >> 2));
        float v0 = fmaf(p0[r], C, fmaf(slopeK, off, t0v)), v1 = fmaf(p1[r], C, fmaf(slopeK, off + 32.f, t0v));
        if (CHECK) { const float x0 = i0 + off, x1 = i0 + off + 32.f; v0 = (x0 >= klo && x0 <= khi) ? v0 : -INFINITY; v1 = (x1 >= klo && x1 <= khi) ? v1 : -INFINITY; }
        p0[r] = v0; p1[r] = v1; }
}
__device__ __forceinline__ float nsa_rowmax(const f32x16& p0, const f32x16& p1) {
    float a = fmaxf(p0[0], p1[0]);
#pragma unroll
    for (int r = 1; r < 16; ++r) a = fmaxf(a, fmaxf(p0[r], p1[r]));
    return fmaxf(a, __shfl_xor(a, 32));
}
__device__ __forceinline__ void nsa_pv(f32x16 (&o)[2], const f32x16& p0, const f32x16& p1, LAS const unsigned char* vb, int lane, int h) {
    bf16x8 pk[4];
#pragma unroll
    for (int s = 0; s < 4; ++s) { v4u w;
        if (s < 2) { w.x = cvtpk(p0[8 * s + 0], p0[8 * s + 1]); w.y = cvtpk(p0[8 * s + 2], p0[8 * s + 3]); w.z = cvtpk(p0[8 * s + 4], p0[8 * s + 5]); w.w = cvtpk(p0[8 * s + 6], p0[8 * s + 7]); }
        else { w.x = cvtpk(p1[8 * (s - 2) + 0], p1[8 * (s - 2) + 1]); w.y = cvtpk(p1[8 * (s - 2) + 2], p1[8 * (s - 2) + 3]); w.z = cvtpk(p1[8 * (s - 2) + 4], p1[8 * (s - 2) + 5]); w.w = cvtpk(p1[8 * (s - 2) + 6], p1[8 * (s - 2) + 7]); }
        pk[s] = __builtin_bit_cast(bf16x8, w); }
    LAS const unsigned char* vp = vb + (4 * h + ((lane & 15) >> 2)) * 64 + ((lane >> 4) & 1) * 32 + (lane & 3) * 8;
#pragma unroll
    for (int dt = 0; dt < 2; ++dt)
#pragma unroll
        for (int s = 0; s < 4; ++s) { const v4i16 lo = __builtin_amdgcn_ds_read_tr16_b64_v4i16((LAS v4i16*)(vp + dt * 4096 + s * 1024)), hi = __builtin_amdgcn_ds_read_tr16_b64_v4i16((LAS v4i16*)(vp + dt * 4096 + s * 1024 + 512));
            const bf16x8 a = (bf16x8){lo[0], lo[1], lo[2], lo[3], hi[0], hi[1], hi[2], hi[3]};
            o[dt] = __builtin_amdgcn_mfma_f32_32x32x16_bf16(a, pk[s], o[dt], 0, 0, 0); }
}
__device__ __forceinline__ void nsa_online(f32x16& p0, f32x16& p1, float& m, float& l, f32x16 (&o)[2]) {
    const float mx = nsa_rowmax(p0, p1), mn = fmaxf(m, mx), mu = (mn == -INFINITY) ? 0.f : mn; const float f = __builtin_amdgcn_exp2f(m - mu);
    float sum = 0.f;
#pragma unroll
    for (int r = 0; r < 16; ++r) { p0[r] = __builtin_amdgcn_exp2f(p0[r] - mu); p1[r] = __builtin_amdgcn_exp2f(p1[r] - mu); sum += p0[r] + p1[r]; }
    l = l * f + sum; m = mn;
    if (__any(f != 1.f)) {
#pragma unroll
        for (int r = 0; r < 16; ++r) { o[0][r] *= f; o[1][r] *= f; } }
}

typedef float f2v __attribute__((ext_vector_type(2)));
__device__ __forceinline__ void nsa_fast(f32x16& p0, f32x16& p1, float c32, float t0v, float& m, float& l, f32x16 (&o)[2]) {
    float mx0 = p0[0], mx1 = p1[0];
#pragma unroll
    for (int r = 1; r < 16; r += 2) { mx0 = __builtin_fmaxf(__builtin_fmaxf(mx0, p0[r]), p0[r < 15 ? r + 1 : r]); mx1 = __builtin_fmaxf(__builtin_fmaxf(mx1, p1[r]), p1[r < 15 ? r + 1 : r]); }
    float mx = __builtin_fmaxf(mx0, mx1 + c32) + t0v; mx = __builtin_fmaxf(mx, __shfl_xor(mx, 32));
    const float mn = __builtin_fmaxf(m, mx), mu = (mn == -INFINITY) ? 0.f : mn; const float f = __builtin_amdgcn_exp2f(m - mu), d = mu - t0v, d1 = d - c32; const f2v d2 = {d, d}, d12 = {d1, d1};
    f2v s2 = {0.f, 0.f};
#pragma unroll
    for (int k = 0; k < 8; ++k) { f2v a = {p0[2 * k], p0[2 * k + 1]}, b = {p1[2 * k], p1[2 * k + 1]}; a = a - d2; b = b - d12;
        a.x = __builtin_amdgcn_exp2f(a.x); a.y = __builtin_amdgcn_exp2f(a.y); b.x = __builtin_amdgcn_exp2f(b.x); b.y = __builtin_amdgcn_exp2f(b.y);
        s2 = s2 + a; s2 = s2 + b; p0[2 * k] = a.x; p0[2 * k + 1] = a.y; p1[2 * k] = b.x; p1[2 * k + 1] = b.y; }
    l = l * f + (s2.x + s2.y); m = mn;
    if (__any(f != 1.f)) {
#pragma unroll
        for (int r = 0; r < 16; ++r) { o[0][r] *= f; o[1][r] *= f; } }
}
__device__ __forceinline__ void nsa_item(const Params& P, LAS unsigned char* lds, int bg, int tile) {
    int tid_l = threadIdx.x; asm volatile("" : "+v"(tid_l)); const int tid = tid_l, lane = tid & 63, wave = tid >> 6, q = lane & 31, h = lane >> 5;
    const int b = bg >> 2, g = bg & 3, t0 = tile * 64, cur = tile;
    const int tl = 8 * wave + (q >> 2), t = t0 + tl, r = q & 3; const size_t tg = (size_t)b * SEQ + t;
    const bf16* qb = (const bf16*)(P.ws + WS_Z); const bf16* kvb = qb + (size_t)T * 1024;
    const bf16* ckp = (const bf16*)(P.ws + WS_CK) + (size_t)bg * 256 * 64; const bf16* cvp = (const bf16*)(P.ws + WS_CV) + (size_t)bg * 256 * 64;
    const bf16* ksp = kvb + 2 * KV_KIND + (size_t)bg * SEQ * 64; const bf16* vsp = kvb + 3 * KV_KIND + (size_t)bg * SEQ * 64;
    const bf16* kwp = kvb + 4 * KV_KIND + (size_t)bg * SEQ * 64; const bf16* vwp = kvb + 5 * KV_KIND + (size_t)bg * SEQ * 64;
    const float* gp = (const float*)(P.ws + WS_GATES) + tg * 48 + (g * 4 + r) * 3;
    LAS float* impA = (LAS float*)(lds + NSA_IMPA); LAS float* impB = (LAS float*)(lds + NSA_IMPB);
    LAS unsigned long long* masks = (LAS unsigned long long*)(lds + NSA_MASK); LAS unsigned long long* uni = (LAS unsigned long long*)(lds + NSA_UNI);
    const int srow = tid >> 3, spc = tid & 7; const unsigned koff = srow * 144 + spc * 16, voff = (spc >> 2) * 4096 + srow * 64 + (spc & 3) * 16; const size_t goff = (size_t)srow * 64 + spc * 8;
    const float slope2 = exp2f(-0.5f * (float)(g * 4 + r + 1)) * LOG2E_F; const float tf = (float)t;
    bf16x8 qf[4];
#pragma unroll
    for (int ks = 0; ks < 4; ++ks) qf[ks] = *(const bf16x8*)(qb + tg * 1024 + g * 256 + r * 64 + 16 * ks + 8 * h);
    { const v4u z4 = {0u, 0u, 0u, 0u};
#pragma unroll
      for (int i = 0; i < 4; ++i) *(LAS v4u*)(lds + NSA_IMPA + (tid * 4 + i) * 16) = z4; }
    if (tid < 8) uni[tid] = 0ull;
    v4u kreg, vreg;
#define KBUF(i) (lds + NSA_KB + (i) * 9216)
#define VBUF(i) (lds + NSA_VB + (i) * 8192)
    f32x16 osum[2], o[2], p0, p1, bo0, zero16;
#pragma unroll
    for (int rr = 0; rr < 16; ++rr) zero16[rr] = 0.f;
    const int nct = (((t0 + 32) >> 4) >> 6) + 1;
    const float cmaxf = t >= 31 ? (float)((t - 31) >> 4) : -1.f; const float cstc = slope2 * (31.f - tf), slopec = 16.f * slope2;
    float m1 = -INFINITY, l1 = 0.f;
    kreg = *(const v4u*)(ckp + (size_t)(nct - 1) * 4096 + goff); *(LAS v4u*)(KBUF(0) + koff) = kreg; __syncthreads();
#pragma unroll 1
    for (int i = 0; i < nct; ++i) { const int ct = nct - 1 - i;
        if (i + 1 < nct) kreg = *(const v4u*)(ckp + (size_t)(ct - 1) * 4096 + goff);
        else { kreg = *(const v4u*)(ckp + (size_t)(nct - 1) * 4096 + goff); vreg = *(const v4u*)(cvp + (size_t)(nct - 1) * 4096 + goff); }
        nsa_qk(p0, p1, KBUF(i & 1), qf, q, h, zero16); nsa_bias<true>(p0, p1, (float)(ct * 64), slopec, cstc, 0.f, cmaxf, h);
        { const float mx = nsa_rowmax(p0, p1), mn = fmaxf(m1, mx), mu = (mn == -INFINITY) ? 0.f : mn; float sum = 0.f;
#pragma unroll
          for (int rr = 0; rr < 16; ++rr) sum += __builtin_amdgcn_exp2f(p0[rr] - mu) + __builtin_amdgcn_exp2f(p1[rr] - mu);
          l1 = l1 * __builtin_amdgcn_exp2f(m1 - mu) + sum; m1 = mn; }
        if (i + 1 < nct) *(LAS v4u*)(KBUF((i + 1) & 1) + koff) = kreg;
        __syncthreads(); }
    l1 += __shfl_xor(l1, 32);
    const float inv1 = l1 > 0.f ? 1.f / l1 : 0.f, mu1 = (m1 == -INFINITY) ? 0.f : m1;
#pragma unroll
    for (int rr = 0; rr < 16; ++rr) { o[0][rr] = 0.f; o[1][rr] = 0.f; }
    *(LAS v4u*)(KBUF(0) + koff) = kreg; *(LAS v4u*)(VBUF(0) + voff) = vreg; __syncthreads();
#pragma unroll 1
    for (int i = 0; i < nct; ++i) { const int ct = nct - 1 - i;
        if (i + 1 < nct) { kreg = *(const v4u*)(ckp + (size_t)(ct - 1) * 4096 + goff); vreg = *(const v4u*)(cvp + (size_t)(ct - 1) * 4096 + goff); }
        else { kreg = *(const v4u*)(ksp + (size_t)cur * 4096 + goff); vreg = *(const v4u*)(vsp + (size_t)cur * 4096 + goff); }
        nsa_qk(p0, p1, KBUF(i & 1), qf, q, h, zero16); nsa_bias<true>(p0, p1, (float)(ct * 64), slopec, cstc, 0.f, cmaxf, h);
#pragma unroll
        for (int rr = 0; rr < 16; ++rr) { p0[rr] = __builtin_amdgcn_exp2f(p0[rr] - mu1) * inv1; p1[rr] = __builtin_amdgcn_exp2f(p1[rr] - mu1) * inv1; }
#pragma unroll
        for (int a = 0; a < 4; ++a) {
            float A0 = quad_sum(p0[4 * a] + p0[4 * a + 1] + p0[4 * a + 2] + 0.5f * p0[4 * a + 3]), B0 = quad_sum(0.5f * p0[4 * a + 3]);
            float A1 = quad_sum(p1[4 * a] + p1[4 * a + 1] + p1[4 * a + 2] + 0.5f * p1[4 * a + 3]), B1 = quad_sum(0.5f * p1[4 * a + 3]);
            if (r == 0) { const int n0 = 16 * ct + 2 * a + h, n1 = n0 + 8; impA[tl * 64 + n0] = A0; impA[tl * 64 + n1] = A1; impB[tl * 64 + n0 + 1] = B0; if (n1 < 63) impB[tl * 64 + n1 + 1] = B1; } }
        nsa_pv(o, p0, p1, VBUF(i & 1), lane, h);
        if (i + 1 < nct) { *(LAS v4u*)(KBUF((i + 1) & 1) + koff) = kreg; *(LAS v4u*)(VBUF((i + 1) & 1) + voff) = vreg; }
        __syncthreads(); }
    { const float g0 = sigmoid_f(gp[0]);
#pragma unroll
      for (int rr = 0; rr < 16; ++rr) { osum[0][rr] = g0 * o[0][rr]; osum[1][rr] = g0 * o[1][rr]; } }
    { const int tkl = lane >> 3, part = lane & 7, tk = 8 * wave + tkl; unsigned key[8];
      { const f32x4 a0 = *(const LAS f32x4*)(impA + tk * 64 + part * 8), a1 = *(const LAS f32x4*)(impA + tk * 64 + part * 8 + 4), b0 = *(const LAS f32x4*)(impB + tk * 64 + part * 8), b1 = *(const LAS f32x4*)(impB + tk * 64 + part * 8 + 4);
        const float im[8] = {a0.x + b0.x, a0.y + b0.y, a0.z + b0.z, a0.w + b0.w, a1.x + b1.x, a1.y + b1.y, a1.z + b1.z, a1.w + b1.w};
#pragma unroll
        for (int e2 = 0; e2 < 8; ++e2) { const int n = part * 8 + e2; const bool forced = (n == 0) || (n == cur) || (n == cur - 1); key[e2] = n <= cur ? (forced ? 0x7F000000u : __float_as_uint(im[e2]) + 1u) : 0u; } }
      unsigned Tk = 0u;
#pragma unroll 1
      for (int bb = 30; bb >= 0; --bb) { const unsigned cand = Tk | (1u << bb); int c = 0;
#pragma unroll
          for (int e2 = 0; e2 < 8; ++e2) c += key[e2] >= cand ? 1 : 0;
          c += __builtin_amdgcn_update_dpp(0, c, 0xB1, 0xF, 0xF, true); c += __builtin_amdgcn_update_dpp(0, c, 0x4E, 0xF, 0xF, true); c += __builtin_amdgcn_update_dpp(0, c, 0x141, 0xF, 0xF, true);
          Tk = c >= 16 ? cand : Tk; }
      int cg = 0, le = 0;
#pragma unroll
      for (int e2 = 0; e2 < 8; ++e2) { cg += key[e2] > Tk ? 1 : 0; le += key[e2] == Tk ? 1 : 0; }
      cg += __builtin_amdgcn_update_dpp(0, cg, 0xB1, 0xF, 0xF, true); cg += __builtin_amdgcn_update_dpp(0, cg, 0x4E, 0xF, 0xF, true); cg += __builtin_amdgcn_update_dpp(0, cg, 0x141, 0xF, 0xF, true);
      int incl = le;
#pragma unroll
      for (int o2 = 1; o2 < 8; o2 <<= 1) { const int v = __shfl_up(incl, o2, 8); if (part >= o2) incl += v; }
      int before = incl - le; const int need = 16 - cg; unsigned byte = 0u;
#pragma unroll
      for (int e2 = 0; e2 < 8; ++e2) { const bool eq = key[e2] == Tk; const bool selb = (key[e2] > Tk || (eq && before < need)) && (part * 8 + e2 <= cur); before += eq ? 1 : 0; byte |= selb ? (1u << e2) : 0u; }
      ((LAS unsigned char*)masks)[tk * 8 + part] = (unsigned char)byte;
      __hip_atomic_fetch_or(uni, (unsigned long long)byte << (8 * part), __ATOMIC_RELAXED, __HIP_MEMORY_SCOPE_WORKGROUP); }
    __syncthreads();
    unsigned long long todo = uni[0]; const unsigned long long mymask = masks[tl];
#define NSA_LOAD(kp_, vp_, n_) { kreg = *(const v4u*)((kp_) + (size_t)(n_) * 4096 + goff); vreg = *(const v4u*)((vp_) + (size_t)(n_) * 4096 + goff); }
#define NSA_STORE(i_) { *(LAS v4u*)(KBUF((i_) & 1) + koff) = kreg; *(LAS v4u*)(VBUF((i_) & 1) + voff) = vreg; }
#define NSA_FAST(i_, t0v_) { nsa_qk(p0, p1, KBUF((i_) & 1), qf, q, h, bo0); nsa_fast(p0, p1, 32.f * slope2, (t0v_), m, l, o); nsa_pv(o, p0, p1, VBUF((i_) & 1), lane, h); }
#define NSA_STEP(CHECK_, i_, basef_, cst_, klo_, khi_) { nsa_qk(p0, p1, KBUF((i_) & 1), qf, q, h, zero16); nsa_bias<CHECK_>(p0, p1, (basef_), slope2, (cst_), (klo_), (khi_), h); nsa_online(p0, p1, m, l, o); nsa_pv(o, p0, p1, VBUF((i_) & 1), lane, h); }
    {
        float m = -INFINITY, l = 0.f; const float cst = -slope2 * tf;
#pragma unroll
        for (int rr = 0; rr < 16; ++rr) { o[0][rr] = 0.f; o[1][rr] = 0.f; bo0[rr] = slope2 * (float)((rr & 3) + 8 * (rr >> 2)); }
        todo &= ~(1ull << cur);
        NSA_STORE(0) __syncthreads();
        int i = 0, nn = todo ? 63 - __clzll((long long)todo) : -1; if (nn >= 0) todo &= ~(1ull << nn);
        if (nn >= 0) NSA_LOAD(ksp, vsp, nn) else NSA_LOAD(kwp, vwp, tile)
        NSA_STEP(true, 0, (float)(cur * 64), cst, 0.f, tf)
        if (nn >= 0) NSA_STORE(1)
        __syncthreads();
#pragma unroll 1
        while (nn >= 0) { const int n = nn; ++i; nn = todo ? 63 - __clzll((long long)todo) : -1; if (nn >= 0) todo &= ~(1ull << nn);
            if (nn >= 0) NSA_LOAD(ksp, vsp, nn) else NSA_LOAD(kwp, vwp, tile)
            const bool sel = (mymask >> n) & 1ull;
            NSA_FAST(i, sel ? fmaf(slope2, (float)(n * 64 + 4 * h), cst) : -INFINITY)
            if (nn >= 0) NSA_STORE(i + 1)
            __syncthreads(); }
        l += __shfl_xor(l, 32); const float gs = sigmoid_f(gp[1]) / l;
#pragma unroll
        for (int rr = 0; rr < 16; ++rr) { osum[0][rr] += gs * o[0][rr]; osum[1][rr] += gs * o[1][rr]; }
    }
    {
        float m = -INFINITY, l = 0.f; const float cst = -slope2 * tf;
#pragma unroll
        for (int rr = 0; rr < 16; ++rr) { o[0][rr] = 0.f; o[1][rr] = 0.f; }
        const int nw = tile < 8 ? tile + 1 : 9, nmid = nw < 8 ? nw : 8;
        NSA_STORE(0) __syncthreads();
        if (nw > 1) NSA_LOAD(kwp, vwp, tile - 1)
        NSA_STEP(true, 0, (float)(tile * 64), cst, 0.f, tf)
        if (nw > 1) NSA_STORE(1)
        __syncthreads();
#pragma unroll 1
        for (int i = 1; i < nmid; ++i) { const int jt = tile - i;
            if (i + 1 < nw) NSA_LOAD(kwp, vwp, jt - 1)
            NSA_FAST(i, fmaf(slope2, (float)(jt * 64 + 4 * h), cst))
            if (i + 1 < nw) NSA_STORE(i + 1)
            __syncthreads(); }
        if (nw == 9) { NSA_STEP(true, 8, (float)((tile - 8) * 64), cst, tf - 511.f, 1e9f) __syncthreads(); }
        l += __shfl_xor(l, 32); const float gs = sigmoid_f(gp[2]) / l;
#pragma unroll
        for (int rr = 0; rr < 16; ++rr) { osum[0][rr] += gs * o[0][rr]; osum[1][rr] += gs * o[1][rr]; }
    }
#undef NSA_LOAD
#undef NSA_STORE
#undef NSA_STEP
#undef NSA_FAST
    { bf16* yp = (bf16*)(P.ws + WS_Y) + tg * DM + g * 256 + r * 64 + 4 * h;
#pragma unroll
      for (int dt = 0; dt < 2; ++dt)
#pragma unroll
          for (int a = 0; a < 4; ++a) { v2u w; w.x = cvtpk(osum[dt][4 * a], osum[dt][4 * a + 1]); w.y = cvtpk(osum[dt][4 * a + 2], osum[dt][4 * a + 3]); *(v2u*)(yp + dt * 32 + a * 8) = w; } }
#undef KBUF
#undef VBUF
}
__device__ __forceinline__ void phase_nsa(const Params& P, LAS unsigned char* lds) {
    for (int it = blockIdx.x; it < 2048; it += gridDim.x) { const int rnd = it / 256, c = it % 256; const int bg = c & 31, tile = 63 - 8 * rnd - (c >> 5); nsa_item(P, lds, bg, tile); }
}

__device__ __forceinline__ void xatt_item(const Params& P, LAS unsigned char* lds, int l, int bh, int blk) {
    int tid_l = threadIdx.x; asm volatile("" : "+v"(tid_l)); const int tid = tid_l, lane = tid & 63, wave = tid >> 6, q = lane & 31, h = lane >> 5;
    const int b = bh >> 2, hh = bh & 3; const size_t t = (size_t)b * SEQ + blk * 256 + wave * 32 + q;
    const bf16* kvp = (const bf16*)(P.ws + WS_MEMKV) + (size_t)(b * 256) * 4096 + l * 2048 + hh * 256;
    const bf16* qp = (const bf16*)(P.ws + WS_QXA) + t * DM + hh * 256 + 8 * h;
#pragma unroll
    for (int half = 0; half < 2; ++half) { v4u kr[8];
#pragma unroll
        for (int i = 0; i < 8; ++i) { const int p = tid + 512 * (half * 8 + i); kr[i] = *(const v4u*)(kvp + (size_t)(p >> 5) * 4096 + (p & 31) * 8); }
#pragma unroll
        for (int i = 0; i < 8; ++i) { const int p = tid + 512 * (half * 8 + i); *(LAS v4u*)(lds + (p >> 5) * 528 + (p & 31) * 16) = kr[i]; } }
    bf16x8 qf[16];
#pragma unroll
    for (int ks = 0; ks < 16; ++ks) qf[ks] = *(const bf16x8*)(qp + 16 * ks);
    __syncthreads();
    const float C = 0.0625f * LOG2E_F;
    v4u pk[16]; float m = 0.f, lsum = 0.f, f0 = 1.f;
#pragma unroll
    for (int half = 0; half < 2; ++half) {
        f32x16 s[4];
#pragma unroll
        for (int kt = 0; kt < 4; ++kt) {
#pragma unroll
            for (int r = 0; r < 16; ++r) s[kt][r] = 0.f;
            LAS const unsigned char* kb = lds + (half * 128 + kt * 32 + q) * 528 + h * 16;
#pragma unroll
            for (int ks = 0; ks < 16; ++ks) s[kt] = __builtin_amdgcn_mfma_f32_32x32x16_bf16(*(const LAS bf16x8*)(kb + ks * 32), qf[ks], s[kt], 0, 0, 0); }
        float mx = s[0][0];
#pragma unroll
        for (int kt = 0; kt < 4; ++kt)
#pragma unroll
            for (int r = 0; r < 16; ++r) mx = fmaxf(mx, s[kt][r]);
        mx = fmaxf(mx, __shfl_xor(mx, 32)) * C;
        const float mn = half == 0 ? mx : fmaxf(m, mx);
        if (half == 1) { f0 = __builtin_amdgcn_exp2f(m - mn); lsum *= f0; }
        m = mn;
        float sum = 0.f;
#pragma unroll
        for (int kt = 0; kt < 4; ++kt) {
#pragma unroll
            for (int r = 0; r < 16; ++r) { s[kt][r] = __builtin_amdgcn_exp2f(fmaf(s[kt][r], C, -mn)); sum += s[kt][r]; }
#pragma unroll
            for (int e = 0; e < 2; ++e) { v4u w; w.x = cvtpk(s[kt][8 * e + 0], s[kt][8 * e + 1]); w.y = cvtpk(s[kt][8 * e + 2], s[kt][8 * e + 3]); w.z = cvtpk(s[kt][8 * e + 4], s[kt][8 * e + 5]); w.w = cvtpk(s[kt][8 * e + 6], s[kt][8 * e + 7]); pk[half * 8 + kt * 2 + e] = w; } }
        lsum += sum;
    }
    lsum += __shfl_xor(lsum, 32); const float invl = 1.f / lsum;
    __syncthreads();
#pragma unroll
    for (int c = 0; c < 2; ++c) { v4u vr[8];
#pragma unroll
        for (int i = 0; i < 8; ++i) { const int p = tid + 512 * i; vr[i] = *(const v4u*)(kvp + 1024 + (size_t)(p >> 4) * 4096 + c * 128 + (p & 15) * 8); }
#pragma unroll
        for (int i = 0; i < 8; ++i) { const int p = tid + 512 * i; *(LAS v4u*)(lds + c * 65536 + ((p & 15) >> 2) * 16384 + (p >> 4) * 64 + (p & 3) * 16) = vr[i]; } }
    __syncthreads();
    bf16* yp = (bf16*)(P.ws + WS_Y) + t * DM + hh * 256 + 4 * h;
    LAS const unsigned char* vp = lds + (4 * h + ((lane & 15) >> 2)) * 64 + ((lane >> 4) & 1) * 32 + (lane & 3) * 8;
#pragma unroll 1
    for (int dt = 0; dt < 8; ++dt) { f32x16 o;
#pragma unroll
        for (int r = 0; r < 16; ++r) o[r] = 0.f;
        LAS const unsigned char* vd = vp + dt * 16384;
#pragma unroll
        for (int s = 0; s < 8; ++s) { const v4i16 lo = __builtin_amdgcn_ds_read_tr16_b64_v4i16((LAS v4i16*)(vd + s * 1024)), hi = __builtin_amdgcn_ds_read_tr16_b64_v4i16((LAS v4i16*)(vd + s * 1024 + 512));
            o = __builtin_amdgcn_mfma_f32_32x32x16_bf16((bf16x8){lo[0], lo[1], lo[2], lo[3], hi[0], hi[1], hi[2], hi[3]}, __builtin_bit_cast(bf16x8, pk[s]), o, 0, 0, 0); }
#pragma unroll
        for (int r = 0; r < 16; ++r) o[r] *= f0;
#pragma unroll
        for (int s = 8; s < 16; ++s) { const v4i16 lo = __builtin_amdgcn_ds_read_tr16_b64_v4i16((LAS v4i16*)(vd + s * 1024)), hi = __builtin_amdgcn_ds_read_tr16_b64_v4i16((LAS v4i16*)(vd + s * 1024 + 512));
            o = __builtin_amdgcn_mfma_f32_32x32x16_bf16((bf16x8){lo[0], lo[1], lo[2], lo[3], hi[0], hi[1], hi[2], hi[3]}, __builtin_bit_cast(bf16x8, pk[s]), o, 0, 0, 0); }
#pragma unroll
        for (int a = 0; a < 4; ++a) { v2u w; w.x = cvtpk(o[4 * a] * invl, o[4 * a + 1] * invl); w.y = cvtpk(o[4 * a + 2] * invl, o[4 * a + 3] * invl); *(v2u*)(yp + dt * 32 + a * 8) = w; } }
    __syncthreads();
}
__device__ __forceinline__ void phase_xatt(const Params& P, LAS unsigned char* lds, int l) {
    for (int it = blockIdx.x; it < 512; it += gridDim.x) { const int c = it % 256, k = it / 256; xatt_item(P, lds, l, c & 31, (c >> 5) + 8 * k); }
}

constexpr size_t WS_DN = 344 * MiB, DN_CHUNK_BYTES = 73728, WS_EGL = 488 * MiB;
constexpr int DNA_RHS = 0, DNA_QB = 65536, DNA_KB = 82944, DNA_AM = 100352, DNA_SSQ = 118784, DNA_GC = 126976;
__device__ __forceinline__ void dna_item(const Params& P, LAS unsigned char* lds, int item) {
    int tid_l = threadIdx.x; asm volatile("" : "+v"(tid_l)); const int tid = tid_l, lane = tid & 63, wave = tid >> 6;
    const int bh = item >> 6, n = item & 63, b = bh >> 2, h = bh & 3, sb = n * 64; const size_t rb = (size_t)b * SEQ;
    const bf16* z = (const bf16*)(P.ws + WS_Z); const float* ba = (const float*)(P.ws + WS_BA); const float* cw = P.in[I_A_CONV];
    unsigned char* ob = P.ws + WS_DN + (size_t)item * DN_CHUNK_BYTES;
    LAS float* rhs = (LAS float*)(lds + DNA_RHS); LAS float* Am = (LAS float*)(lds + DNA_AM); LAS float* ssq = (LAS float*)(lds + DNA_SSQ);
    LAS float* gcs = (LAS float*)(lds + DNA_GC); LAS float* bet = gcs + 64; LAS float* egc = gcs + 128; LAS float* ekd = gcs + 192;
    const float SC = 0.08838834764831845f;
    { const int gd = tid & 15, tq = tid >> 4, d0 = gd * 8;
      f32x4 wa[3][4][2]; v4u za[3][2][4];
#pragma unroll
      for (int part = 0; part < 3; ++part) { const int ch0 = part * 512 + h * 128 + d0;
#pragma unroll
          for (int kk = 0; kk < 4; ++kk) { wa[part][kk][0] = *(const f32x4*)(cw + kk * 1536 + ch0); wa[part][kk][1] = *(const f32x4*)(cw + kk * 1536 + ch0 + 4); }
#pragma unroll
          for (int tt = 0; tt < 2; ++tt)
#pragma unroll
              for (int kk = 0; kk < 4; ++kk) { const int sp = sb + tq + 32 * tt - 3 + kk; za[part][tt][kk] = (v4u){0u, 0u, 0u, 0u}; if (sp >= 0) za[part][tt][kk] = *(const v4u*)(z + (rb + sp) * 2560 + 512 + ch0); } }
      __builtin_amdgcn_sched_barrier(0);
    if (wave == 0) { const size_t t = rb + sb + lane; const float bl = ba[t * 8 + h], al = ba[t * 8 + 4 + h] + P.in[I_A_DTB][h]; const float sp = al > 20.f ? al : log1pf(__expf(al));
        float g = -__expf(P.in[I_A_ALOG][h]) * sp;
#pragma unroll
        for (int o = 1; o < 64; o <<= 1) { const float v = __shfl_up(g, o); if (lane >= o) g += v; }
        const float gl = __shfl(g, 63);
        gcs[lane] = g; bet[lane] = sigmoid_f(bl); egc[lane] = __expf(g); ekd[lane] = __expf(gl - g);
        if (lane == 63) ((float*)(P.ws + WS_EGL))[item] = __expf(g); }
      __syncthreads();
#pragma unroll
      for (int part = 0; part < 3; ++part) {
#pragma unroll
          for (int tt = 0; tt < 2; ++tt) { const int tl = tq + 32 * tt;
              float a[8];
#pragma unroll
              for (int e2 = 0; e2 < 8; ++e2) a[e2] = 0.f;
#pragma unroll
              for (int kk = 0; kk < 4; ++kk) { const v4u zv = za[part][tt][kk]; const f32x4 w0 = wa[part][kk][0], w1 = wa[part][kk][1];
                  a[0] += w0.x * bf2f(zv.x & 0xffff); a[1] += w0.y * bf2f(zv.x >> 16); a[2] += w0.z * bf2f(zv.y & 0xffff); a[3] += w0.w * bf2f(zv.y >> 16);
                  a[4] += w1.x * bf2f(zv.z & 0xffff); a[5] += w1.y * bf2f(zv.z >> 16); a[6] += w1.z * bf2f(zv.w & 0xffff); a[7] += w1.w * bf2f(zv.w >> 16); }
              float q2 = 0.f;
#pragma unroll
              for (int e2 = 0; e2 < 8; ++e2) { a[e2] = a[e2] * __builtin_amdgcn_rcpf(1.f + __builtin_amdgcn_exp2f(-LOG2E_F * a[e2])); q2 += a[e2] * a[e2]; }
              if (part < 2) {
                  q2 += __shfl_xor(q2, 1); q2 += __shfl_xor(q2, 2); q2 += __shfl_xor(q2, 4); q2 += __shfl_xor(q2, 8);
                  const float rs = rsqrtf(q2 + EPS);
#pragma unroll
                  for (int e2 = 0; e2 < 8; ++e2) a[e2] *= rs;
                  v4u wv; wv.x = cvtpk(a[0], a[1]); wv.y = cvtpk(a[2], a[3]); wv.z = cvtpk(a[4], a[5]); wv.w = cvtpk(a[6], a[7]);
                  *(LAS v4u*)(lds + (part == 0 ? DNA_QB : DNA_KB) + tl * 272 + d0 * 2) = wv;
                  if (part == 0) { const float f = SC * egc[tl]; v4u g4; g4.x = cvtpk(a[0] * f, a[1] * f); g4.y = cvtpk(a[2] * f, a[3] * f); g4.z = cvtpk(a[4] * f, a[5] * f); g4.w = cvtpk(a[6] * f, a[7] * f);
                      *(v4u*)(ob + 16384 + (((tl >> 4) * 4 + (d0 >> 5)) * 64 + (tl & 15) + 16 * ((d0 >> 3) & 3)) * 16) = g4; }
                  else { const float f = ekd[tl], fb = bet[tl] * egc[tl];
                      *(LAS f32x4*)(rhs + tl * 256 + d0) = (f32x4){a[0] * fb, a[1] * fb, a[2] * fb, a[3] * fb}; *(LAS f32x4*)(rhs + tl * 256 + d0 + 4) = (f32x4){a[4] * fb, a[5] * fb, a[6] * fb, a[7] * fb};
                      bf16* kd = (bf16*)(ob + 32768) + ((((d0 >> 4) * 2 + (tl >> 5)) * 64 + 16 * ((tl >> 3) & 3)) * 8) + (tl & 7);
#pragma unroll
                      for (int e2 = 0; e2 < 8; ++e2) kd[(((d0 & 15) + e2) * 8)] = (bf16)f2bf(a[e2] * f); } }
              else { const float fb = bet[tl];
                  *(LAS f32x4*)(rhs + tl * 256 + 128 + d0) = (f32x4){a[0] * fb, a[1] * fb, a[2] * fb, a[3] * fb}; *(LAS f32x4*)(rhs + tl * 256 + 128 + d0 + 4) = (f32x4){a[4] * fb, a[5] * fb, a[6] * fb, a[7] * fb}; } } } }
    __syncthreads();
    if (wave < 6) { const int isq = wave >= 3, jb = wave - 3 * isq, it = jb >= 1, jt = jb == 2; const int q = lane & 31, hh = lane >> 5;
        f32x16 d;
#pragma unroll
        for (int r = 0; r < 16; ++r) d[r] = 0.f;
        LAS const unsigned char* ap = lds + (isq ? DNA_QB : DNA_KB) + (it * 32 + q) * 272 + hh * 16; LAS const unsigned char* bp = lds + DNA_KB + (jt * 32 + q) * 272 + hh * 16;
#pragma unroll
        for (int ks = 0; ks < 8; ++ks) d = __builtin_amdgcn_mfma_f32_32x32x16_bf16(*(const LAS bf16x8*)(ap + ks * 32), *(const LAS bf16x8*)(bp + ks * 32), d, 0, 0, 0);
        const int j = jt * 32 + q; const float gj = gcs[j];
#pragma unroll
        for (int r = 0; r < 16; ++r) { const int i = it * 32 + (r & 3) + 8 * (r >> 2) + 4 * hh; const float dec = __expf(fminf(gcs[i] - gj, 0.f));
            if (!isq) Am[(j & 1) * 2304 + i * 36 + (j >> 1)] = i > j ? d[r] * bet[i] * dec : 0.f;
            else ((bf16*)(ob + 65536))[((((i >> 4) * 2 + (j >> 5)) * 64 + (i & 15) + 16 * ((j >> 3) & 3)) * 8) + (j & 7)] = (bf16)f2bf(i >= j ? d[r] * SC * dec : 0.f); } }
    else if (wave == 6) { const v4u z4 = {0u, 0u, 0u, 0u}; *(v4u*)(ob + 65536 + ((0 * 2 + 1) * 64 + lane) * 16) = z4; *(v4u*)(ob + 65536 + ((1 * 2 + 1) * 64 + lane) * 16) = z4; }
    __syncthreads();
    if (tid < 256) { const int cp = tid >> 1, par = tid & 1, c = 2 * cp; LAS const float* Ap = Am + par * 2304; f2v x[32];
#pragma unroll
      for (int jj = 0; jj < 32; ++jj) x[jj] = (f2v){0.f, 0.f};
      f32x4 ab[2][8]; f2v rb[2]; f2v xl[4] = {{0.f, 0.f}, {0.f, 0.f}, {0.f, 0.f}, {0.f, 0.f}};
      rb[0] = *(const LAS f2v*)(rhs + c);
      unsigned* wp = (unsigned*)((bf16*)ob + (((c >> 5) * 64 + 16 * ((c >> 3) & 3)) * 8) + (c & 7));
      const int dv = c - 128; unsigned char* up = ob + 49152 + (((dv >> 4) * 4) * 64 + (dv & 15)) * 8;
#pragma unroll
      for (int i = 0; i < 64; ++i) {
          if (i + 1 < 64) {
#pragma unroll
              for (int j4 = 0; j4 < ((i + 2) / 2 + 3) / 4; ++j4) ab[(i + 1) & 1][j4] = *(const LAS f32x4*)(Ap + (i + 1) * 36 + 4 * j4);
              rb[(i + 1) & 1] = *(const LAS f2v*)(rhs + (i + 1) * 256 + c); }
          __builtin_amdgcn_sched_barrier(0);
          f2v ac4[4] = {{0.f, 0.f}, {0.f, 0.f}, {0.f, 0.f}, {0.f, 0.f}};
#pragma unroll
          for (int jj = 0; jj < (i + 1) / 2; ++jj) { const float a = ab[i & 1][jj >> 2][jj & 3]; ac4[jj & 3] = ac4[jj & 3] + (f2v){a, a} * x[jj]; }
          f2v acc = (ac4[0] + ac4[1]) + (ac4[2] + ac4[3]);
          acc.x += __int_as_float(__builtin_amdgcn_update_dpp(0, __float_as_int(acc.x), 0xB1, 0xF, 0xF, true)); acc.y += __int_as_float(__builtin_amdgcn_update_dpp(0, __float_as_int(acc.y), 0xB1, 0xF, 0xF, true));
          const f2v xi = rb[i & 1] - acc;
          x[i >> 1] = ((i & 1) == par) ? xi : x[i >> 1];
          xl[i & 3] = xi;
          if (tid < 128) { if ((i & 1) == par) wp[(((i >> 4) * 4) * 64 + (i & 15)) * 4] = cvtpk(xi.x, xi.y); }
          else if ((i & 3) == 3 && ((i >> 2) & 1) == par) { v2u w0, w1; w0.x = cvtpk(xl[0].x, xl[1].x); w0.y = cvtpk(xl[2].x, xl[3].x); w1.x = cvtpk(xl[0].y, xl[1].y); w1.y = cvtpk(xl[2].y, xl[3].y);
              unsigned char* u0 = up + (((i >> 2) >> 2) * 64 + 16 * ((i >> 2) & 3)) * 8; *(v2u*)u0 = w0; *(v2u*)(u0 + 8) = w1; }
          __builtin_amdgcn_sched_barrier(0);
      } }
    __syncthreads();
}
__device__ __forceinline__ void phase_dna(const Params& P, LAS unsigned char* lds) { for (int it = blockIdx.x; it < 2048; it += gridDim.x) dna_item(P, lds, it); }

typedef float f32x4v __attribute__((ext_vector_type(4)));
template <bool HI> struct DnFrag { bf16x8 m1[4]; bf16x8 x2[2]; bf16x8 kd[2]; float eg; };
template <bool HI> __device__ __forceinline__ void dnb_load(DnFrag<HI>& f, const unsigned char* base, const float* egl, int n, int wave, int lane, int sl) {
    const unsigned char* cb = base + (size_t)n * DN_CHUNK_BYTES; const int ct = wave & 3;
    const unsigned char* m1 = cb + (HI ? 16384 : 0) + ((ct * 4) * 64 + lane) * 16;
#pragma unroll
    for (int ks = 0; ks < 4; ++ks) f.m1[ks] = *(const bf16x8*)(m1 + ks * 1024);
#pragma unroll
    for (int ks = 0; ks < 2; ++ks) f.kd[ks] = *(const bf16x8*)(cb + 32768 + ((wave * 2 + ks) * 64 + lane) * 16);
    if (HI) {
#pragma unroll
        for (int ks = 0; ks < 2; ++ks) f.x2[ks] = *(const bf16x8*)(cb + 65536 + ((ct * 2 + ks) * 64 + lane) * 16); }
    else { const v2u uu = *(const v2u*)(cb + 49152 + ((sl * 4 + ct) * 64 + lane) * 8); f.x2[0] = __builtin_bit_cast(bf16x8, (v4u){uu.x, uu.y, 0u, 0u}); }
    f.eg = egl[n];
}
template <bool HI> __device__ __forceinline__ void dnb_loop(const unsigned char* base, const float* egl, bf16* yo, LAS unsigned char* lds, int wave, int lane, int sl) {
    const int ct = wave & 3; LAS unsigned char* St = lds; LAS unsigned char* vnT = lds + 4352;
    LAS const unsigned char* stb = St + (lane & 15) * 272 + (lane >> 4) * 16; LAS const unsigned char* vnb = vnT + (lane & 15) * 144 + (lane >> 4) * 16;
    f32x4v Sacc = {0.f, 0.f, 0.f, 0.f};
    DnFrag<HI> fr[4];
#pragma unroll
    for (int u = 0; u < 4; ++u) dnb_load<HI>(fr[u], base, egl, u, wave, lane, sl);
    __syncthreads();
#pragma unroll 1
    for (int n0 = 0; n0 < 64; n0 += 4) {
#pragma unroll
        for (int u = 0; u < 4; ++u) { const int n = n0 + u;
            f32x4v acc = {0.f, 0.f, 0.f, 0.f};
#pragma unroll
            for (int ks = 0; ks < 4; ++ks) acc = __builtin_amdgcn_mfma_f32_16x16x32_bf16(fr[u].m1[ks], *(const LAS bf16x8*)(stb + ks * 64), acc, 0, 0, 0);
            if (!HI) { const v4u uu = __builtin_bit_cast(v4u, fr[u].x2[0]); const float u0 = bf2f(uu.x & 0xffff), u1 = bf2f(uu.x >> 16), u2 = bf2f(uu.y & 0xffff), u3 = bf2f(uu.y >> 16);
                v2u w; w.x = cvtpk(u0 - acc[0], u1 - acc[1]); w.y = cvtpk(u2 - acc[2], u3 - acc[3]); *(LAS v2u*)(vnT + (lane & 15) * 144 + (16 * ct + 4 * (lane >> 4)) * 2) = w; }
            __syncthreads();
            const bf16x8 v0 = *(const LAS bf16x8*)(vnb), v1 = *(const LAS bf16x8*)(vnb + 64);
            if (HI) { acc = __builtin_amdgcn_mfma_f32_16x16x32_bf16(fr[u].x2[0], v0, acc, 0, 0, 0); acc = __builtin_amdgcn_mfma_f32_16x16x32_bf16(fr[u].x2[1], v1, acc, 0, 0, 0);
                bf16* yp = yo + (size_t)n * 64 * DM;
#pragma unroll
                for (int r = 0; r < 4; ++r) yp[(size_t)r * DM] = (bf16)f2bf(acc[r]); }
            Sacc = Sacc * fr[u].eg;
            Sacc = __builtin_amdgcn_mfma_f32_16x16x32_bf16(fr[u].kd[0], v0, Sacc, 0, 0, 0); Sacc = __builtin_amdgcn_mfma_f32_16x16x32_bf16(fr[u].kd[1], v1, Sacc, 0, 0, 0);
            { v2u w; w.x = cvtpk(Sacc[0], Sacc[1]); w.y = cvtpk(Sacc[2], Sacc[3]); *(LAS v2u*)(St + (lane & 15) * 272 + (16 * wave + 4 * (lane >> 4)) * 2) = w; }
            dnb_load<HI>(fr[u], base, egl, n + 4 < 64 ? n + 4 : 63, wave, lane, sl);
            __syncthreads();
        }
    }
}
__device__ __forceinline__ void phase_dnb(const Params& P, LAS unsigned char* lds) {
    int tid_l = threadIdx.x; asm volatile("" : "+v"(tid_l)); const int tid = tid_l, lane = tid & 63, wave = __builtin_amdgcn_readfirstlane(tid >> 6);
    const int x = blockIdx.x; if (x >= 256) return;
    const int xcd = x & 7, idx = x >> 3, bh = xcd * 4 + (idx >> 3), sl = idx & 7, b = bh >> 2, h = bh & 3, ct = wave & 3;
    const unsigned char* base = P.ws + WS_DN + (size_t)bh * 64 * DN_CHUNK_BYTES; const float* egl = (const float*)(P.ws + WS_EGL) + bh * 64;
    bf16* yo = (bf16*)(P.ws + WS_Y) + ((size_t)b * SEQ + 16 * ct + 4 * (lane >> 4)) * DM + 512 + h * 128 + sl * 16 + (lane & 15);
    if (tid < 272) *(LAS v4u*)(lds + tid * 16) = (v4u){0u, 0u, 0u, 0u};
    if (wave < 4) dnb_loop<false>(base, egl, yo, lds, wave, lane, sl); else dnb_loop<true>(base, egl, yo, lds, wave, lane, sl);
}
__device__ __forceinline__ void phase_dnc(const Params& P, LAS unsigned char* lds) {
    int tid_l = threadIdx.x; asm volatile("" : "+v"(tid_l)); const int tid = tid_l, lane = tid & 63, wave = tid >> 6;
    const int gw = blockIdx.x * NWAVES + wave, NGW = gridDim.x * NWAVES;
    const bf16* z = (const bf16*)(P.ws + WS_Z); bf16* y = (bf16*)(P.ws + WS_Y);
    float on[8];
#pragma unroll
    for (int e = 0; e < 8; ++e) on[e] = P.in[I_A_ONORM][(lane & 15) * 8 + e];
    for (int it0 = gw; it0 < T; it0 += 4 * NGW) {
        const int hh = lane >> 4, d0 = (lane & 15) * 8; v4u ov[4], gv[4];
#pragma unroll
        for (int u = 0; u < 4; ++u) { const int it = it0 + u * NGW; if (it < T) { ov[u] = *(const v4u*)(y + (size_t)it * DM + 512 + hh * 128 + d0); gv[u] = *(const v4u*)(z + (size_t)it * 2560 + 2048 + hh * 128 + d0); } }
#pragma unroll
        for (int u = 0; u < 4; ++u) { const int it = it0 + u * NGW; if (it >= T) break;
            float o[8] = {bf2f(ov[u].x & 0xffff), bf2f(ov[u].x >> 16), bf2f(ov[u].y & 0xffff), bf2f(ov[u].y >> 16), bf2f(ov[u].z & 0xffff), bf2f(ov[u].z >> 16), bf2f(ov[u].w & 0xffff), bf2f(ov[u].w >> 16)};
            const float g[8] = {bf2f(gv[u].x & 0xffff), bf2f(gv[u].x >> 16), bf2f(gv[u].y & 0xffff), bf2f(gv[u].y >> 16), bf2f(gv[u].z & 0xffff), bf2f(gv[u].z >> 16), bf2f(gv[u].w & 0xffff), bf2f(gv[u].w >> 16)};
            float s = 0.f;
#pragma unroll
            for (int e = 0; e < 8; ++e) s += o[e] * o[e];
            s += __shfl_xor(s, 1); s += __shfl_xor(s, 2); s += __shfl_xor(s, 4); s += __shfl_xor(s, 8);
            const float rs = rsqrtf(s * (1.f / 128.f) + EPS);
#pragma unroll
            for (int e = 0; e < 8; ++e) o[e] = o[e] * rs * on[e] * (g[e] * __builtin_amdgcn_rcpf(1.f + __builtin_amdgcn_exp2f(-LOG2E_F * g[e])));
            v4u w; w.x = cvtpk(o[0], o[1]); w.y = cvtpk(o[2], o[3]); w.z = cvtpk(o[4], o[5]); w.w = cvtpk(o[6], o[7]);
            *(v4u*)(y + (size_t)it * DM + 512 + hh * 128 + d0) = w; } }
    phase_pool(P, lds);
}

constexpr size_t WS_CTL = 118 * MiB; constexpr int CTL_BYTES = 16384, LDS_CTL_OFF = 147392;
#define XB_TMO      128
#define XB_XCNT(j)  (256  + 64 * (j))
#define XB_XSUB(j)  (1280 + 64 * (j))
#define XB_XGEN(j)  (2304 + 64 * (j))
#define XB_TOP      3328
#define XB_TOPGEN   3392
#define XCD_BAR_WORDS 3456
#define XB_SPIN_CAP (1u << 18)

__device__ __forceinline__ unsigned xb_ld(unsigned* p)              { return __hip_atomic_load(p, __ATOMIC_RELAXED, __HIP_MEMORY_SCOPE_AGENT); }
__device__ __forceinline__ unsigned xb_add(unsigned* p, unsigned v) { return __hip_atomic_fetch_add(p, v, __ATOMIC_RELAXED, __HIP_MEMORY_SCOPE_AGENT); }
__device__ __forceinline__ unsigned xb_xcc_id() { return (unsigned)__builtin_amdgcn_s_getreg((3 << 11) | 20) & 0xFu; }
#define XB_SPIN(cond, bar) do { unsigned _sp = 0; while (cond) { __builtin_amdgcn_s_sleep(1); \
    if ((++_sp & 255u) == 0u) { if (xb_ld(&(bar)[XB_TMO])) break; if (_sp > XB_SPIN_CAP) { atomicAdd(&(bar)[XB_TMO], 1u); break; } } } } while (0)

struct XcdBarrier {
    unsigned* bar; unsigned x;
    volatile LAS unsigned* st;
};

__device__ __forceinline__ XcdBarrier xcd_barrier_post(unsigned* bar, volatile LAS unsigned* st) {
    XcdBarrier b; b.bar = bar; b.x = xb_xcc_id(); b.st = st;
    if (threadIdx.x == 0) (void)xb_add(&bar[XB_XCNT(b.x)], 1u);
    return b;
}
__device__ __forceinline__ void xcd_barrier_complete(unsigned* bar, unsigned x, unsigned& nloc, unsigned& nx) {
    const unsigned G = gridDim.x * gridDim.y * gridDim.z;
    unsigned sum, cnt, mine, sp = 0u;
    for (;;) {
        sum = 0u; cnt = 0u; mine = 0u;
#pragma unroll
        for (unsigned j = 0; j < 16; ++j) { const unsigned c = xb_ld(&bar[XB_XCNT(j)]); sum += c; cnt += (c > 0u) ? 1u : 0u; mine = (j == x) ? c : mine; }
        if (sum == G) break;
        __builtin_amdgcn_s_sleep(1);
        if ((++sp & 255u) == 0u) { if (xb_ld(&bar[XB_TMO])) break; if (sp > XB_SPIN_CAP) { atomicAdd(&bar[XB_TMO], 1u); break; } }
    }
    nloc = mine > 0u ? mine : 1u; nx = cnt > 0u ? cnt : 1u;
}

__device__ __forceinline__ void xcd_barrier(const XcdBarrier& b) {
    asm volatile("s_waitcnt vmcnt(0)" ::: "memory");
    __syncthreads();
    if (threadIdx.x == 0) {
        unsigned* bar = b.bar;
        __builtin_amdgcn_s_waitcnt(0);
        unsigned nloc = b.st[0], nx = b.st[1];
        if (nloc == 0u) { xcd_barrier_complete(bar, b.x, nloc, nx); b.st[0] = nloc; b.st[1] = nx; }
        const unsigned old = xb_add(&bar[XB_XSUB(b.x)], 1u);
        const unsigned gen = old / nloc;
        if (old + 1u == (gen + 1u) * nloc) {
            __builtin_amdgcn_fence(__ATOMIC_RELEASE, "agent");
            asm volatile("s_waitcnt vmcnt(0)" ::: "memory");
            const unsigned og = xb_add(&bar[XB_TOP], 1u);
            const unsigned tg = og / nx;
            if (og + 1u == (tg + 1u) * nx) xb_add(&bar[XB_TOPGEN], 1u);
            else XB_SPIN(xb_ld(&bar[XB_TOPGEN]) == tg, bar);
            __builtin_amdgcn_fence(__ATOMIC_ACQUIRE, "agent");
            xb_add(&bar[XB_XGEN(b.x)], 1u);
            asm volatile("s_waitcnt vmcnt(0)" ::: "memory");
        } else {
            XB_SPIN(xb_ld(&bar[XB_XGEN(b.x)]) == gen, bar);
            __builtin_amdgcn_fence(__ATOMIC_ACQUIRE, "agent");
            asm volatile("s_waitcnt vmcnt(0)" ::: "memory");
        }
    }
    __syncthreads();
}

constexpr int LDS_RS_OFF = 131072;
template <class E> __device__ __forceinline__ void run_gemm(LAS unsigned char* lds, const bf16* A, const bf16* Bt, int M, int N, int K, const E& e, const float* ss = nullptr) {
    pg8::Gemm g{A, Bt, M, N, K}; pg8::StaticOrder So; So.init(M, N, (int)gridDim.x, (int)blockIdx.x);
    if (ss) { pg8::Unit u; LAS float* rs = (LAS float*)(lds + LDS_RS_OFF);
        for (int i = 0; So.next(i, u); ++i) { const int r = threadIdx.x; if (r < 256) rs[256 * i + r] = pg8::row_rstd(ss, u.pm * 256 + r); }
        __syncthreads(); }
    pg8::gemm_phase<E, pg8::StaticOrder, true, true>(lds, g, So, e);
}
constexpr int N_PHASES = 22;
#ifndef MK_PER_PHASE
#define MK_PER_PHASE 0
#endif

template <int ph> __device__ __forceinline__ void do_phase(const Params& P, LAS unsigned char* lds) {
    unsigned char* ws = P.ws;
    bf16* xh = (bf16*)(ws + WS_XH); float* ss = (float*)(ws + WS_SS); bf16* yb = (bf16*)(ws + WS_Y); bf16* zb = (bf16*)(ws + WS_Z);
    if constexpr (ph == 0) phase_prologue(P, lds);
    else if constexpr (ph == 1) {
        pg8::Gemm g{xh, (const bf16*)(ws + WS_AIN), T, 2816, 1024, (const bf16*)(ws + WS_MEMH), (const bf16*)(ws + WS_XKV)};
        pg8::DualOrder So; So.init(T, 2816, 2048, 4096, (int)gridDim.x, (int)blockIdx.x);
        { pg8::Unit u; LAS float* rs = (LAS float*)(lds + LDS_RS_OFF);
          for (int i = 0; So.next(i, u); ++i) { const int r = threadIdx.x; if (r < 256 && u.kind == 0) rs[256 * i + r] = pg8::row_rstd(ss, u.pm * 256 + r); }
          __syncthreads(); }
        pg8::EpiDual<pg8::EpiInA, pg8::EpiBf<0>> e{{zb, (float*)(ws + WS_BA), (LAS float*)(lds + LDS_RS_OFF)}, {(bf16*)(ws + WS_MEMKV), 4096, nullptr, 1.f}};
        pg8::gemm_phase<pg8::EpiDual<pg8::EpiInA, pg8::EpiBf<0>>, pg8::DualOrder, true, true>(lds, g, So, e); }
    else if constexpr (ph == 2) phase_dna(P, lds);
    else if constexpr (ph == 3) phase_dnb(P, lds);
    else if constexpr (ph == 4) phase_dnc(P, lds);
    else if constexpr (ph == 11) { pg8::EpiInC e{zb, zb + (size_t)T * 1024, (float*)(ws + WS_GATES), (LAS float*)(lds + LDS_RS_OFF)}; run_gemm(lds, xh, (const bf16*)(ws + WS_CIN), T, 2560, 1024, e, ss);   }
    else if constexpr (ph == 12) { const int kvs = (int)blockIdx.x >> 5;
        if (kvs < 2) { pg8::EpiF32 e{(float*)(ws + (kvs ? WS_P01V : WS_P01K)), 256};
            pg8::Gemm g{zb + (size_t)T * 1024 + (size_t)kvs * KV_KIND, (const bf16*)(ws + (kvs ? WS_CMPV : WS_CMPK)), 8192, 256, 1024}; pg8::StaticOrder So; So.init(8192, 256, (int)gridDim.x, (int)blockIdx.x & 31);
            pg8::gemm_phase<pg8::EpiF32, pg8::StaticOrder, true, true>(lds, g, So, e);
            pg8::Unit u; So.next(0, u);
            __builtin_amdgcn_fence(__ATOMIC_RELEASE, "agent"); asm volatile("s_waitcnt vmcnt(0)" ::: "memory"); __syncthreads(); __builtin_amdgcn_fence(__ATOMIC_ACQUIRE, "agent"); asm volatile("s_waitcnt vmcnt(0)" ::: "memory");
            cmpfin_bg(P, lds, kvs, u.pm); }
        else { const int gwi = ((int)blockIdx.x - 64) * NWAVES + (int)(threadIdx.x >> 6), ngwi = ((int)gridDim.x - 64) * NWAVES; phase_gates(P, lds, gwi, ngwi); phase_conv_late(P, lds, gwi, ngwi); } }
    else if constexpr (ph == 13) { }
    else if constexpr (ph == 14) phase_nsa(P, lds);
    else if constexpr (ph == 21) phase_final(P);
    else { constexpr int l = ph >= 15 ? 1 : 0, k = ph - (l ? 15 : 5);
        if constexpr (k == 1) {
            { pg8::EpiBf<0> e{(bf16*)(ws + WS_QXA), 1024, (LAS float*)(lds + LDS_RS_OFF), 1.f}; run_gemm(lds, xh, (const bf16*)(ws + WS_XQ) + (size_t)l * 1048576, T, 1024, 1024, e, ss); } }
        else if constexpr (k == 2) phase_xatt(P, lds, l);
        else if constexpr (k == 4) { pg8::EpiBf<1> e{(bf16*)(ws + WS_HMID), 4096, (LAS float*)(lds + LDS_RS_OFF), 1.f}; run_gemm(lds, xh, (const bf16*)(ws + WS_F1) + (size_t)l * 4194304, T, 4096, 1024, e, ss); }
        else { const bf16* A = k == 5 ? (const bf16*)(ws + WS_HMID) : yb; constexpr int K = k == 5 ? 4096 : 1024;
            const bf16* Bt = k == 0 ? (const bf16*)(ws + (l ? WS_COUT : WS_AOUT)) : k == 3 ? (const bf16*)(ws + WS_XO) + (size_t)l * 1048576 : (const bf16*)(ws + WS_F2) + (size_t)l * 4194304;
            if constexpr (ph == 5) { pg8::EpiRes<true> e{xh, ss, P.in[I_X]}; run_gemm(lds, A, Bt, T, 1024, K, e); }
            else { pg8::EpiRes<false> e{xh, ss, nullptr}; run_gemm(lds, A, Bt, T, 1024, K, e); } } }
}
__global__ void __launch_bounds__(NTHR, 2) trunk_fwd(Params P) {
    extern __shared__ __attribute__((aligned(16))) unsigned char lds_raw[];
    LAS unsigned char* lds = (LAS unsigned char*)lds_raw;
    cg::grid_group grid = cg::this_grid();
    const int lo = P.ph_lo, hi = P.ph_hi;
#ifndef PROBE_PH
#define PROBE_PH -1
#endif
    if (threadIdx.x < 2) ((LAS unsigned*)(lds + LDS_CTL_OFF))[threadIdx.x] = 0u;
    __syncthreads();
    const XcdBarrier bar = xcd_barrier_post((unsigned*)(P.ws + WS_CTL), (volatile LAS unsigned*)(lds + LDS_CTL_OFF));
    if (P.ph_lo < 0) grid.sync();
#define SEAM(k) { xcd_barrier(bar); }
#define RUN(k) if (lo <= (k) && (k) < hi) { if ((k) == PROBE_PH) { do_phase<(k)>(P, lds); SEAM(k) } do_phase<(k)>(P, lds); if ((k) + 1 < hi) SEAM(k) }
    RUN(0) RUN(1) RUN(2) RUN(3) RUN(4) RUN(5) RUN(6) RUN(7) RUN(8) RUN(9) RUN(10) RUN(11) RUN(12) RUN(14) RUN(15) RUN(16) RUN(17) RUN(18) RUN(19) RUN(20) RUN(21)
#undef RUN
}

extern "C" void kernel_launch(void* const* d_in, const int* in_sizes, int n_in, void* d_out, int out_size, void* d_ws, size_t ws_size, hipStream_t stream) {
    static int grid = 0;
    if (grid == 0) {
        if (n_in != N_IN || in_sizes[0] != T * DM || out_size != T * DM || ws_size < WS_END) { fprintf(stderr, "kernel_launch: unexpected shapes (n_in %d, in0 %d, out %d, ws %zu)\n", n_in, n_in > 0 ? in_sizes[0] : -1, out_size, ws_size); grid = -1; return; }
        int dev = 0, cus = 0, per_cu = 0;
        if (hipGetDevice(&dev) != hipSuccess || hipDeviceGetAttribute(&cus, hipDeviceAttributeMultiprocessorCount, dev) != hipSuccess) { grid = -1; return; }
        if (hipFuncSetAttribute((const void*)trunk_fwd, hipFuncAttributeMaxDynamicSharedMemorySize, LDS_BYTES) != hipSuccess) { fprintf(stderr, "kernel_launch: hipFuncSetAttribute failed\n"); grid = -1; return; }
        if (hipOccupancyMaxActiveBlocksPerMultiprocessor(&per_cu, (const void*)trunk_fwd, NTHR, LDS_BYTES) != hipSuccess || per_cu < 1) { fprintf(stderr, "kernel_launch: occupancy query says %d blocks/CU\n", per_cu); (void)hipGetLastError(); grid = -1; return; }
        grid = cus;
        fprintf(stderr, "kernel_launch: %d CUs, %d blocks/CU by the occupancy query, grid %d\n", cus, per_cu, grid);
    }
    if (grid < 0) return;
    Params p{};
    for (int i = 0; i < N_IN; ++i) p.in[i] = (const float*)d_in[i];
    p.out = (float*)d_out; p.ws = (unsigned char*)d_ws;
#if MK_PER_PHASE
    for (int ph = 0; ph < N_PHASES; ++ph) { p.ph_lo = ph; p.ph_hi = ph + 1; hipLaunchKernelGGL(trunk_fwd, dim3(grid), dim3(NTHR), LDS_BYTES, stream, p); }
#else
    p.ph_lo = 0; p.ph_hi = N_PHASES;
    if (hipMemsetAsync((char*)d_ws + WS_CTL, 0, CTL_BYTES, stream) != hipSuccess) { fprintf(stderr, "kernel_launch: memset of the barrier words failed\n"); return; }
    void* args[] = {&p};
    hipError_t e = hipLaunchCooperativeKernel((const void*)trunk_fwd, dim3(grid), dim3(NTHR), args, LDS_BYTES, stream);
    if (e != hipSuccess) fprintf(stderr, "kernel_launch: cooperative launch failed: %s (grid %d)\n", hipGetErrorString(e), grid);
#endif
}
```

Before: 2.838 ms.

## Replace grid seams with group barriers, fuse xattn into Q GEMM, reuse output as scratch

Several full-grid barriers become barriers over smaller groups of blocks, scoped per XCD slice or per team. The cross-attention item loop now runs inside the Q-projection phase, which removes one phase and its seam. The pooling mixer moves into the DeltaNet phase with an atomic work queue, and the Y/QXA buffers move into the output tensor. Other changes: nontemporal loads and stores, skipping top-k selection for early tiles, ballot-skipping unselected blocks in NSA, and a reordered NSA tile schedule. These aim to cut barrier stalls and load imbalance, at the cost of fragile ordering assumptions that hold only when the grid is 256.

```diff
diff --git a/kernel.hip b/kernel.hip
--- a/kernel.hip
+++ b/kernel.hip
@@ -284,6 +284,12 @@
 typedef float f32x2_t __attribute__((ext_vector_type(2))); typedef __bf16 bf16x2_t __attribute__((ext_vector_type(2)));
 __device__ __forceinline__ unsigned cvtpk(float lo, float hi) { f32x2_t v = {lo, hi}; bf16x2_t b = __builtin_convertvector(v, bf16x2_t); return __builtin_bit_cast(unsigned, b); }
 
+#ifndef TEAM_A
+#define TEAM_A 1
+#endif
+#ifndef TEAM_B
+#define TEAM_B 0
+#endif
 constexpr int NWAVES = 8, NTHR = 512;
 constexpr int T = 32768, SEQ = 4096, DM = 1024, FF = 4096;
 constexpr int LDS_BYTES = 147456;
@@ -298,7 +304,9 @@
 constexpr size_t WS_F1 = 32 * MiB, WS_F2 = 48 * MiB, WS_CMPK = 64 * MiB, WS_CMPV = 64 * MiB + 512 * 1024, WS_CBIAS = 65 * MiB;
 constexpr size_t WS_MEMH = 66 * MiB, WS_MEMKV = 74 * MiB, WS_SS = 90 * MiB, WS_BA = 92 * MiB, WS_GATES = 93 * MiB, WS_CK = 99 * MiB, WS_CV = 100 * MiB;
 constexpr size_t WS_P01K = 101 * MiB, WS_P01V = 109 * MiB, WS_POOLW = 117 * MiB;
-constexpr size_t WS_Z = 120 * MiB, WS_Y = 280 * MiB, WS_QXA = 344 * MiB, WS_XH = 408 * MiB, WS_HMID = 120 * MiB, WS_END = 489 * MiB;
+#define Y_BASE(P)   ((unsigned char*)(P).out)
+#define QXA_BASE(P) ((unsigned char*)(P).out + 64 * MiB)
+constexpr size_t WS_Z = 120 * MiB, WS_Y = 280 * MiB, WS_QXA = 344 * MiB, WS_XH = 408 * MiB, WS_HMID = 120 * MiB, WS_END = 491 * MiB;
 constexpr size_t KV_KIND = (size_t)T * 256;
 
 struct Params { const float* in[N_IN]; float* out; unsigned char* ws; int ph_lo, ph_hi; };
@@ -323,7 +331,7 @@
 __device__ __forceinline__ void transpose_item(const float* W, int K, int N, int ld, const float* gain, bf16* WT, int row_off, LAS float* scr, int item, int lane) {
     const int nblk = N / 32, kb = item / nblk, nb = item % nblk, k0 = 64 * kb, n0 = 32 * nb;
 #pragma unroll
-    for (int i = 0; i < 8; ++i) { const int kk = 8 * i + (lane >> 3), nn = (lane & 7) * 4; f32x4 v = *(const f32x4*)(W + (size_t)(k0 + kk) * ld + n0 + nn); if (gain) v = v * gain[k0 + kk];
+    for (int i = 0; i < 8; ++i) { const int kk = 8 * i + (lane >> 3), nn = (lane & 7) * 4; f32x4 v = __builtin_nontemporal_load((const f32x4*)(W + (size_t)(k0 + kk) * ld + n0 + nn)); if (gain) v = v * gain[k0 + kk];
         scr[kk * 33 + nn] = v.x; scr[kk * 33 + nn + 1] = v.y; scr[kk * 33 + nn + 2] = v.z; scr[kk * 33 + nn + 3] = v.w; }
     LDS_WAIT();
     const int c = lane & 7;
@@ -377,7 +385,7 @@
 #pragma unroll
           for (int u = 0; u < 4; ++u) { const int m = m0 + u * NGW; if (m < T) { const f32x4* xr = (const f32x4*)(P.in[I_X] + (size_t)m * DM) + lane;
 #pragma unroll
-                  for (int j = 0; j < 4; ++j) v[u][j] = xr[64 * j]; } }
+                  for (int j = 0; j < 4; ++j) v[u][j] = __builtin_nontemporal_load(xr + 64 * j); } }
 #pragma unroll
           for (int u = 0; u < 4; ++u) { const int m = m0 + u * NGW; if (m >= T) break; float s = 0.f;
 #pragma unroll
@@ -390,7 +398,7 @@
     { bf16* mh = (bf16*)(ws + WS_MEMH);
       for (int m = gw; m < 2048; m += NGW) { const f32x4* xr = (const f32x4*)(P.in[I_MEM] + (size_t)m * DM) + lane; f32x4 v[4]; float s = 0.f;
 #pragma unroll
-          for (int j = 0; j < 4; ++j) { v[j] = xr[64 * j]; s += (v[j].x * v[j].x + v[j].y * v[j].y) + (v[j].z * v[j].z + v[j].w * v[j].w); }
+          for (int j = 0; j < 4; ++j) { v[j] = __builtin_nontemporal_load(xr + 64 * j); s += (v[j].x * v[j].x + v[j].y * v[j].y) + (v[j].z * v[j].z + v[j].w * v[j].w); }
           const float rs = rsqrtf(wave_sum(s) * (1.f / DM) + EPS);
           v2u* o8 = (v2u*)(mh + (size_t)m * DM) + lane;
 #pragma unroll
@@ -410,12 +418,12 @@
         TJOB(P.in[I_FF_W2] + 4194304, 4096, 1024, 1024, nullptr, (bf16*)(ws + WS_F2) + 4194304, 0)
     }
 }
-__device__ __forceinline__ void phase_gates(const Params& P, LAS unsigned char* lds, int gw, int NGW) {
+__device__ __forceinline__ void phase_gates(const Params& P, LAS unsigned char* lds, int gw, int NGW, int rg0, int nrg) {
     const int tid = threadIdx.x, lane = tid & 63; unsigned char* ws = P.ws;
     const bf16* wg = (const bf16*)(ws + WS_CIN) + (size_t)2560 * 1024; const bf16* xh = (const bf16*)(ws + WS_XH); const float* ss = (const float*)(ws + WS_SS); float* gates = (float*)(ws + WS_GATES);
     for (int p = tid; p < 48 * 128; p += NTHR) *(LAS v4u*)(lds + p * 16) = *(const v4u*)(wg + (size_t)p * 8);
     __syncthreads();
-    for (int rg = gw; rg < T / 16; rg += NGW) { const int t0 = rg * 16;
+    for (int rgl = gw; rgl < nrg; rgl += NGW) { const int t0 = (rg0 + rgl) * 16;
         f32x4 acc[3] = {{0.f, 0.f, 0.f, 0.f}, {0.f, 0.f, 0.f, 0.f}, {0.f, 0.f, 0.f, 0.f}};
         const bf16* ap = xh + (size_t)(t0 + (lane & 15)) * DM + 8 * (lane >> 4); LAS const unsigned char* bp = lds + (lane & 15) * 2048 + (lane >> 4) * 16;
 #pragma unroll 4
@@ -435,13 +443,15 @@
     for (int m = gw; m < T; m += NGW) { f32x4* orow = (f32x4*)(P.out + (size_t)m * DM); const f32x4* gr = (const f32x4*)P.in[I_FLN];
         const float rs = pg8::row_rstd(ss, m);
 #pragma unroll
-        for (int j = 0; j < 2; ++j) { const v4u p = *(const v4u*)(xh + (size_t)m * DM + (j * 64 + lane) * 8); const f32x4 g0 = gr[(j * 64 + lane) * 2], g1 = gr[(j * 64 + lane) * 2 + 1];
-            orow[(j * 64 + lane) * 2] = (f32x4){bf2f(p.x & 0xffff) * rs * g0.x, bf2f(p.x >> 16) * rs * g0.y, bf2f(p.y & 0xffff) * rs * g0.z, bf2f(p.y >> 16) * rs * g0.w};
-            orow[(j * 64 + lane) * 2 + 1] = (f32x4){bf2f(p.z & 0xffff) * rs * g1.x, bf2f(p.z >> 16) * rs * g1.y, bf2f(p.w & 0xffff) * rs * g1.z, bf2f(p.w >> 16) * rs * g1.w}; } }
-}
-__device__ __forceinline__ void phase_pool(const Params& P, LAS unsigned char* lds) {
-    int tid_l = threadIdx.x; asm volatile("" : "+v"(tid_l)); const int tid = tid_l, lane = tid & 63, wave = tid >> 6; const int g = blockIdx.x & 3, win = 2 << g;
-    const bf16* z = (const bf16*)(P.ws + WS_Z); bf16* y = (bf16*)(P.ws + WS_Y);
+        for (int j = 0; j < 2; ++j) { const v4u p = __builtin_nontemporal_load((const v4u*)(xh + (size_t)m * DM + (j * 64 + lane) * 8)); const f32x4 g0 = gr[(j * 64 + lane) * 2], g1 = gr[(j * 64 + lane) * 2 + 1];
+            __builtin_nontemporal_store((f32x4){bf2f(p.x & 0xffff) * rs * g0.x, bf2f(p.x >> 16) * rs * g0.y, bf2f(p.y & 0xffff) * rs * g0.z, bf2f(p.y >> 16) * rs * g0.w}, orow + (j * 64 + lane) * 2);
+            __builtin_nontemporal_store((f32x4){bf2f(p.z & 0xffff) * rs * g1.x, bf2f(p.z >> 16) * rs * g1.y, bf2f(p.w & 0xffff) * rs * g1.z, bf2f(p.w >> 16) * rs * g1.w}, orow + (j * 64 + lane) * 2 + 1); } }
+}
+template <bool DYN> __device__ __forceinline__ void phase_pool(const Params& P, LAS unsigned char* lds) {
+    int tid_l = threadIdx.x; asm volatile("" : "+v"(tid_l)); const int tid = tid_l, lane = tid & 63, wave = tid >> 6;
+    const bool al = TEAM_A && gridDim.x == 256u; const int c_ = blockIdx.x;
+    const int g = al ? (c_ >> 3) & 3 : c_ & 3, win = 2 << g, it0 = al ? (c_ & 7) * 256 + (c_ >> 3) : c_, its = al ? 32 : (int)gridDim.x, itn = al ? (c_ & 7) * 256 + 256 : 2048;
+    const bf16* z = (const bf16*)(P.ws + WS_Z); bf16* y = (bf16*)(Y_BASE(P));
     LAS unsigned short* ur = (LAS unsigned short*)lds;
     LAS unsigned char* yp = lds + 20480;
     const int nt = wave & 3, mt = wave >> 2, q = lane & 31, h = lane >> 5;
@@ -451,13 +461,18 @@
       for (int ks = 0; ks < 8; ++ks) bfr[ks] = *(const bf16x8*)(bt + 16 * ks); }
     v4u pre[3];
 #define POOL_LOAD(it_) { const int t0_ = ((it_) >> 2) * 64, s0_ = t0_ & (SEQ - 1); _Pragma("unroll") for (int j = 0; j < 3; ++j) { const int p = tid + 512 * j, row = p >> 4, pc = p & 15; pre[j] = (v4u){0u, 0u, 0u, 0u}; \
-        if (p < 79 * 16 && s0_ + row - 15 >= 0) pre[j] = *(const v4u*)(z + (size_t)(t0_ + row - 15) * 2560 + g * 128 + pc * 8); } }
-    int it = blockIdx.x; if (it < 2048) POOL_LOAD(it)
-    for (; it < 2048; it += gridDim.x) { const int t0 = (it >> 2) * 64, s0 = t0 & (SEQ - 1);
+        if (p < 79 * 16 && s0_ + row - 15 >= 0) pre[j] = __builtin_nontemporal_load((const v4u*)(z + (size_t)(t0_ + row - 15) * 2560 + g * 128 + pc * 8)); } }
+    unsigned* qc = (unsigned*)(P.ws + 118 * MiB  ) + 14336 + 64 * ((c_ & 7) * 4 + g); volatile LAS unsigned* nx = (volatile LAS unsigned*)(lds + 147392   + 16); const int qb = (c_ & 7) * 256 + g;
+    int it = it0, itnext = it0 + its;
+    if (DYN) { if (tid == 0) nx[0] = __hip_atomic_fetch_add(qc, 2u, __ATOMIC_RELAXED, __HIP_MEMORY_SCOPE_AGENT); __syncthreads(); const int j0 = (int)nx[0]; __syncthreads();
+        it = j0 < 64 ? qb + 4 * j0 : itn; itnext = j0 + 1 < 64 ? qb + 4 * (j0 + 1) : itn; }
+    if (it < itn) POOL_LOAD(it)
+    while (it < itn) { const int t0 = (it >> 2) * 64, s0 = t0 & (SEQ - 1); unsigned popped = 0u;
+        if (DYN && tid == 0) popped = __hip_atomic_fetch_add(qc, 1u, __ATOMIC_RELAXED, __HIP_MEMORY_SCOPE_AGENT);
 #pragma unroll
         for (int j = 0; j < 3; ++j) { const int p = tid + 512 * j; if (p < 79 * 16) *(LAS v4u*)(lds + (p >> 4) * 256 + (p & 15) * 16) = pre[j]; }
         __syncthreads();
-        if (it + (int)gridDim.x < 2048) POOL_LOAD(it + (int)gridDim.x)
+        if (itnext < itn) POOL_LOAD(itnext)
         { const int c = tid & 127, tq = tid >> 7; float sum = 0.f;
           for (int j = 1; j < win; ++j) sum += bf2f(ur[(tq * 16 + 15 - j) * 128 + c]);
 #pragma unroll 4
@@ -465,6 +480,7 @@
               const float cnt = (float)((s + 1 < win) ? s + 1 : win);
               *(LAS unsigned short*)(yp + tl * 272 + c * 2) = (unsigned short)f2bf(sum / cnt - u);
               sum -= bf2f(ur[(tl + 16 - win) * 128 + c]); } }
+        if (DYN && tid == 0) nx[0] = popped;
         __syncthreads();
         { f32x16 acc;
 #pragma unroll
@@ -475,13 +491,14 @@
           bf16* yo = y + (size_t)(t0 + mt * 32 + q) * DM + g * 128 + nt * 32 + 4 * h;
 #pragma unroll
           for (int a = 0; a < 4; ++a) { v2u w; w.x = cvtpk(acc[4 * a], acc[4 * a + 1]); w.y = cvtpk(acc[4 * a + 2], acc[4 * a + 3]); *(v2u*)(yo + 8 * a) = w; } }
+        { int itnn = itnext + its; if (DYN) { const int jn = (int)nx[0]; itnn = jn < 64 ? qb + 4 * jn : itn; } it = itnext; itnext = itnn; }
     }
 #undef POOL_LOAD
     __syncthreads();
 }
 __device__ __forceinline__ void dn_naive_item(const Params& P, LAS unsigned char* lds, int item) {
     int tid_l = threadIdx.x; asm volatile("" : "+v"(tid_l)); const int tid = tid_l, lane = tid & 63, wave = tid >> 6; const int b = item >> 2, h = item & 3;
-    const bf16* z = (const bf16*)(P.ws + WS_Z); bf16* y = (bf16*)(P.ws + WS_Y); const float* ba = (const float*)(P.ws + WS_BA);
+    const bf16* z = (const bf16*)(P.ws + WS_Z); bf16* y = (bf16*)(Y_BASE(P)); const float* ba = (const float*)(P.ws + WS_BA);
     LAS float* qs = (LAS float*)lds; LAS float* ks = qs + 8192; LAS float* vs = ks + 8192; LAS float* ot = vs + 8192; LAS float* bet = ot + 8192; LAS float* egs = bet + 64;
     const float* cw = P.in[I_A_CONV];
     const float a_exp = __expf(P.in[I_A_ALOG][h]), dtb = P.in[I_A_DTB][h];
@@ -529,7 +546,7 @@
 __device__ __forceinline__ void phase_xatt_naive(const Params& P, LAS unsigned char* lds, int l) {
     int tid_l = threadIdx.x; asm volatile("" : "+v"(tid_l)); const int tid = tid_l, lane = tid & 63, wave = tid >> 6;
     const int gw = blockIdx.x * NWAVES + wave, NGW = gridDim.x * NWAVES;
-    const bf16* qx = (const bf16*)(P.ws + WS_QXA); const bf16* kv = (const bf16*)(P.ws + WS_MEMKV) + (size_t)l * 2048 * 2048; bf16* y = (bf16*)(P.ws + WS_Y);
+    const bf16* qx = (const bf16*)(QXA_BASE(P)); const bf16* kv = (const bf16*)(P.ws + WS_MEMKV) + (size_t)l * 2048 * 2048; bf16* y = (bf16*)(Y_BASE(P));
     LAS float* qf = (LAS float*)(lds + wave * 8192); LAS float* pw = qf + 1024;
     for (int t = gw; t < T; t += NGW) { const int b = t >> 12;
         { const v4u a = *(const v4u*)(qx + (size_t)t * DM + lane * 16), c = *(const v4u*)(qx + (size_t)t * DM + lane * 16 + 8); LAS float* d = qf + lane * 16;
@@ -599,7 +616,7 @@
     const int gw = blockIdx.x * NWAVES + wave, NGW = gridDim.x * NWAVES;
     const bf16* qb = (const bf16*)(P.ws + WS_Z); const bf16* kvb = qb + (size_t)T * 1024;
     const bf16* ck = (const bf16*)(P.ws + WS_CK); const bf16* cv = (const bf16*)(P.ws + WS_CV);
-    const float* gates = (const float*)(P.ws + WS_GATES); bf16* y = (bf16*)(P.ws + WS_Y);
+    const float* gates = (const float*)(P.ws + WS_GATES); bf16* y = (bf16*)(Y_BASE(P));
     LAS float* qf = (LAS float*)(lds + wave * 8192); LAS float* pc = qf + 256; LAS float* ps = pc + 1024;
     for (int it = gw; it < 4 * T; it += NGW) {
         const int t = it & 4095, g = (it >> 12) & 3, b = it >> 14; const size_t tg = (size_t)b * SEQ + t; const int bg = b * 4 + g;
@@ -808,6 +825,10 @@
     { const float g0 = sigmoid_f(gp[0]);
 #pragma unroll
       for (int rr = 0; rr < 16; ++rr) { osum[0][rr] = g0 * o[0][rr]; osum[1][rr] = g0 * o[1][rr]; } }
+    if (cur < 16) {
+        const int tkl = lane >> 3, part = lane & 7, tk = 8 * wave + tkl; const unsigned long long all = (2ull << cur) - 1ull; const unsigned byte = (unsigned)(all >> (8 * part)) & 0xffu;
+        ((LAS unsigned char*)masks)[tk * 8 + part] = (unsigned char)byte; if (tid == 0) uni[0] = all; }
+    else
     { const int tkl = lane >> 3, part = lane & 7, tk = 8 * wave + tkl; unsigned key[8];
       { const f32x4 a0 = *(const LAS f32x4*)(impA + tk * 64 + part * 8), a1 = *(const LAS f32x4*)(impA + tk * 64 + part * 8 + 4), b0 = *(const LAS f32x4*)(impB + tk * 64 + part * 8), b1 = *(const LAS f32x4*)(impB + tk * 64 + part * 8 + 4);
         const float im[8] = {a0.x + b0.x, a0.y + b0.y, a0.z + b0.z, a0.w + b0.w, a1.x + b1.x, a1.y + b1.y, a1.z + b1.z, a1.w + b1.w};
@@ -853,7 +874,7 @@
         while (nn >= 0) { const int n = nn; ++i; nn = todo ? 63 - __clzll((long long)todo) : -1; if (nn >= 0) todo &= ~(1ull << nn);
             if (nn >= 0) NSA_LOAD(ksp, vsp, nn) else NSA_LOAD(kwp, vwp, tile)
             const bool sel = (mymask >> n) & 1ull;
-            NSA_FAST(i, sel ? fmaf(slope2, (float)(n * 64 + 4 * h), cst) : -INFINITY)
+            if (__builtin_amdgcn_ballot_w64(sel) != 0ull) { NSA_FAST(i, sel ? fmaf(slope2, (float)(n * 64 + 4 * h), cst) : -INFINITY) }
             if (nn >= 0) NSA_STORE(i + 1)
             __syncthreads(); }
         l += __shfl_xor(l, 32); const float gs = sigmoid_f(gp[1]) / l;
@@ -885,7 +906,7 @@
 #undef NSA_STORE
 #undef NSA_STEP
 #undef NSA_FAST
-    { bf16* yp = (bf16*)(P.ws + WS_Y) + tg * DM + g * 256 + r * 64 + 4 * h;
+    { bf16* yp = (bf16*)(Y_BASE(P)) + tg * DM + g * 256 + r * 64 + 4 * h;
 #pragma unroll
       for (int dt = 0; dt < 2; ++dt)
 #pragma unroll
@@ -894,14 +915,14 @@
 #undef VBUF
 }
 __device__ __forceinline__ void phase_nsa(const Params& P, LAS unsigned char* lds) {
-    for (int it = blockIdx.x; it < 2048; it += gridDim.x) { const int rnd = it / 256, c = it % 256; const int bg = c & 31, tile = 63 - 8 * rnd - (c >> 5); nsa_item(P, lds, bg, tile); }
+    for (int it = blockIdx.x; it < 2048; it += gridDim.x) { const int rnd = it / 256, c = it % 256; const int bg = TEAM_B && gridDim.x == 256u ? (c & 7) * 4 + ((c >> 3) & 3) : c & 31, j = gridDim.x == 256u ? c >> 5 : c >> 5, tile = 63 - 8 * rnd - ((rnd & 1) ? 7 - j : j); nsa_item(P, lds, bg, tile); }
 }
 
 __device__ __forceinline__ void xatt_item(const Params& P, LAS unsigned char* lds, int l, int bh, int blk) {
     int tid_l = threadIdx.x; asm volatile("" : "+v"(tid_l)); const int tid = tid_l, lane = tid & 63, wave = tid >> 6, q = lane & 31, h = lane >> 5;
     const int b = bh >> 2, hh = bh & 3; const size_t t = (size_t)b * SEQ + blk * 256 + wave * 32 + q;
     const bf16* kvp = (const bf16*)(P.ws + WS_MEMKV) + (size_t)(b * 256) * 4096 + l * 2048 + hh * 256;
-    const bf16* qp = (const bf16*)(P.ws + WS_QXA) + t * DM + hh * 256 + 8 * h;
+    const bf16* qp = (const bf16*)(QXA_BASE(P)) + t * DM + hh * 256 + 8 * h;
 #pragma unroll
     for (int half = 0; half < 2; ++half) { v4u kr[8];
 #pragma unroll
@@ -951,7 +972,7 @@
 #pragma unroll
         for (int i = 0; i < 8; ++i) { const int p = tid + 512 * i; *(LAS v4u*)(lds + c * 65536 + ((p & 15) >> 2) * 16384 + (p >> 4) * 64 + (p & 3) * 16) = vr[i]; } }
     __syncthreads();
-    bf16* yp = (bf16*)(P.ws + WS_Y) + t * DM + hh * 256 + 4 * h;
+    bf16* yp = (bf16*)(Y_BASE(P)) + t * DM + hh * 256 + 4 * h;
     LAS const unsigned char* vp = lds + (4 * h + ((lane & 15) >> 2)) * 64 + ((lane >> 4) & 1) * 32 + (lane & 3) * 8;
 #pragma unroll 1
     for (int dt = 0; dt < 8; ++dt) { f32x16 o;
@@ -974,13 +995,14 @@
     for (int it = blockIdx.x; it < 512; it += gridDim.x) { const int c = it % 256, k = it / 256; xatt_item(P, lds, l, c & 31, (c >> 5) + 8 * k); }
 }
 
-constexpr size_t WS_DN = 344 * MiB, DN_CHUNK_BYTES = 73728, WS_EGL = 488 * MiB;
+constexpr size_t WS_DN = 280 * MiB, WS_DN7 = 472 * MiB, DN_CHUNK_BYTES = 73728, WS_EGL = 490 * MiB;
+__device__ __forceinline__ size_t dn_off(int bh) { return bh < 28 ? WS_DN + (size_t)bh * 64 * 73728 : WS_DN7 + (size_t)(bh - 28) * 64 * 73728; }
 constexpr int DNA_RHS = 0, DNA_QB = 65536, DNA_KB = 82944, DNA_AM = 100352, DNA_SSQ = 118784, DNA_GC = 126976;
 __device__ __forceinline__ void dna_item(const Params& P, LAS unsigned char* lds, int item) {
     int tid_l = threadIdx.x; asm volatile("" : "+v"(tid_l)); const int tid = tid_l, lane = tid & 63, wave = tid >> 6;
     const int bh = item >> 6, n = item & 63, b = bh >> 2, h = bh & 3, sb = n * 64; const size_t rb = (size_t)b * SEQ;
     const bf16* z = (const bf16*)(P.ws + WS_Z); const float* ba = (const float*)(P.ws + WS_BA); const float* cw = P.in[I_A_CONV];
-    unsigned char* ob = P.ws + WS_DN + (size_t)item * DN_CHUNK_BYTES;
+    unsigned char* ob = P.ws + dn_off(bh) + (size_t)n * DN_CHUNK_BYTES;
     LAS float* rhs = (LAS float*)(lds + DNA_RHS); LAS float* Am = (LAS float*)(lds + DNA_AM); LAS float* ssq = (LAS float*)(lds + DNA_SSQ);
     LAS float* gcs = (LAS float*)(lds + DNA_GC); LAS float* bet = gcs + 64; LAS float* egc = gcs + 128; LAS float* ekd = gcs + 192;
     const float SC = 0.08838834764831845f;
@@ -1077,7 +1099,9 @@
       } }
     __syncthreads();
 }
-__device__ __forceinline__ void phase_dna(const Params& P, LAS unsigned char* lds) { for (int it = blockIdx.x; it < 2048; it += gridDim.x) dna_item(P, lds, it); }
+__device__ __forceinline__ void phase_dna(const Params& P, LAS unsigned char* lds) {
+    if (TEAM_A && gridDim.x == 256u) { const int c = blockIdx.x; for (int r = 0; r < 8; ++r) dna_item(P, lds, (c & 7) * 256 + (c >> 3) + 32 * r); }
+    else for (int it = blockIdx.x; it < 2048; it += gridDim.x) dna_item(P, lds, it); }
 
 typedef float f32x4v __attribute__((ext_vector_type(4)));
 template <bool HI> struct DnFrag { bf16x8 m1[4]; bf16x8 x2[2]; bf16x8 kd[2]; float eg; };
@@ -1129,24 +1153,25 @@
     int tid_l = threadIdx.x; asm volatile("" : "+v"(tid_l)); const int tid = tid_l, lane = tid & 63, wave = __builtin_amdgcn_readfirstlane(tid >> 6);
     const int x = blockIdx.x; if (x >= 256) return;
     const int xcd = x & 7, idx = x >> 3, bh = xcd * 4 + (idx >> 3), sl = idx & 7, b = bh >> 2, h = bh & 3, ct = wave & 3;
-    const unsigned char* base = P.ws + WS_DN + (size_t)bh * 64 * DN_CHUNK_BYTES; const float* egl = (const float*)(P.ws + WS_EGL) + bh * 64;
-    bf16* yo = (bf16*)(P.ws + WS_Y) + ((size_t)b * SEQ + 16 * ct + 4 * (lane >> 4)) * DM + 512 + h * 128 + sl * 16 + (lane & 15);
+    const unsigned char* base = P.ws + dn_off(bh); const float* egl = (const float*)(P.ws + WS_EGL) + bh * 64;
+    bf16* yo = (bf16*)(Y_BASE(P)) + ((size_t)b * SEQ + 16 * ct + 4 * (lane >> 4)) * DM + 512 + h * 128 + sl * 16 + (lane & 15);
     if (tid < 272) *(LAS v4u*)(lds + tid * 16) = (v4u){0u, 0u, 0u, 0u};
     if (wave < 4) dnb_loop<false>(base, egl, yo, lds, wave, lane, sl); else dnb_loop<true>(base, egl, yo, lds, wave, lane, sl);
 }
 __device__ __forceinline__ void phase_dnc(const Params& P, LAS unsigned char* lds) {
     int tid_l = threadIdx.x; asm volatile("" : "+v"(tid_l)); const int tid = tid_l, lane = tid & 63, wave = tid >> 6;
-    const int gw = blockIdx.x * NWAVES + wave, NGW = gridDim.x * NWAVES;
-    const bf16* z = (const bf16*)(P.ws + WS_Z); bf16* y = (bf16*)(P.ws + WS_Y);
+    const bool al = TEAM_A && gridDim.x == 256u;
+    const int gw = al ? (int)(blockIdx.x >> 3) * NWAVES + wave : (int)blockIdx.x * NWAVES + wave, NGW = al ? 32 * NWAVES : (int)gridDim.x * NWAVES, TB = al ? (int)(blockIdx.x & 7) * SEQ : 0, TL = al ? SEQ : T;
+    const bf16* z = (const bf16*)(P.ws + WS_Z) + (size_t)TB * 2560; bf16* y = (bf16*)(Y_BASE(P)) + (size_t)TB * DM;
     float on[8];
 #pragma unroll
     for (int e = 0; e < 8; ++e) on[e] = P.in[I_A_ONORM][(lane & 15) * 8 + e];
-    for (int it0 = gw; it0 < T; it0 += 4 * NGW) {
+    for (int it0 = gw; it0 < TL; it0 += 4 * NGW) {
         const int hh = lane >> 4, d0 = (lane & 15) * 8; v4u ov[4], gv[4];
 #pragma unroll
-        for (int u = 0; u < 4; ++u) { const int it = it0 + u * NGW; if (it < T) { ov[u] = *(const v4u*)(y + (size_t)it * DM + 512 + hh * 128 + d0); gv[u] = *(const v4u*)(z + (size_t)it * 2560 + 2048 + hh * 128 + d0); } }
-#pragma unroll
-        for (int u = 0; u < 4; ++u) { const int it = it0 + u * NGW; if (it >= T) break;
+        for (int u = 0; u < 4; ++u) { const int it = it0 + u * NGW; if (it < TL) { ov[u] = __builtin_nontemporal_load((const v4u*)(y + (size_t)it * DM + 512 + hh * 128 + d0)); gv[u] = __builtin_nontemporal_load((const v4u*)(z + (size_t)it * 2560 + 2048 + hh * 128 + d0)); } }
+#pragma unroll
+        for (int u = 0; u < 4; ++u) { const int it = it0 + u * NGW; if (it >= TL) break;
             float o[8] = {bf2f(ov[u].x & 0xffff), bf2f(ov[u].x >> 16), bf2f(ov[u].y & 0xffff), bf2f(ov[u].y >> 16), bf2f(ov[u].z & 0xffff), bf2f(ov[u].z >> 16), bf2f(ov[u].w & 0xffff), bf2f(ov[u].w >> 16)};
             const float g[8] = {bf2f(gv[u].x & 0xffff), bf2f(gv[u].x >> 16), bf2f(gv[u].y & 0xffff), bf2f(gv[u].y >> 16), bf2f(gv[u].z & 0xffff), bf2f(gv[u].z >> 16), bf2f(gv[u].w & 0xffff), bf2f(gv[u].w >> 16)};
             float s = 0.f;
@@ -1158,10 +1183,10 @@
             for (int e = 0; e < 8; ++e) o[e] = o[e] * rs * on[e] * (g[e] * __builtin_amdgcn_rcpf(1.f + __builtin_amdgcn_exp2f(-LOG2E_F * g[e])));
             v4u w; w.x = cvtpk(o[0], o[1]); w.y = cvtpk(o[2], o[3]); w.z = cvtpk(o[4], o[5]); w.w = cvtpk(o[6], o[7]);
             *(v4u*)(y + (size_t)it * DM + 512 + hh * 128 + d0) = w; } }
-    phase_pool(P, lds);
-}
-
-constexpr size_t WS_CTL = 118 * MiB; constexpr int CTL_BYTES = 16384, LDS_CTL_OFF = 147392;
+    if (!(TEAM_A && gridDim.x == 256u)) phase_pool<false>(P, lds);
+}
+
+constexpr size_t WS_CTL = 118 * MiB; constexpr int CTL_BYTES = 65536, LDS_CTL_OFF = 147392;
 #define XB_TMO      128
 #define XB_XCNT(j)  (256  + 64 * (j))
 #define XB_XSUB(j)  (1280 + 64 * (j))
@@ -1230,6 +1255,25 @@
     __syncthreads();
 }
 
+template <bool TEAM> __device__ __forceinline__ void grp_barrier(unsigned* bar, unsigned target, volatile LAS unsigned* same) {
+    asm volatile("s_waitcnt vmcnt(0)" ::: "memory");
+    __syncthreads();
+    if (threadIdx.x == 0) {
+        const unsigned c = blockIdx.x, g = TEAM ? 64u + (c & 7u) : (c & 7u) * 8u + ((c >> 3) & 7u); unsigned* gc = bar + 4096 + 64 * g;
+        __builtin_amdgcn_s_waitcnt(0);
+        unsigned sm = *same;
+        if (sm == 0u) { const unsigned m = xb_ld(bar + 8960 + 64 * g); sm = (m & (m - 1u)) == 0u && m != 0u ? 1u : 2u; *same = sm; }
+        if (sm != 1u) { __builtin_amdgcn_fence(__ATOMIC_RELEASE, "agent"); asm volatile("s_waitcnt vmcnt(0)" ::: "memory"); }
+        (void)xb_add(gc, 1u);
+        XB_SPIN(xb_ld(gc) < target, bar);
+        __builtin_amdgcn_fence(__ATOMIC_ACQUIRE, "agent");
+        asm volatile("s_waitcnt vmcnt(0)" ::: "memory");
+    }
+    __syncthreads();
+}
+constexpr int team_ordinal(int k) { return k == 1 ? 1 : k == 2 ? 2 : k == 3 ? 3 : k == 11 ? 4 : 0; }
+constexpr int grp_ordinal(int k) { return k == 5 ? 1 : k == 6 ? 2 : k == 8 ? 3 : k == 9 ? 4 : k == 15 ? 5 : k == 16 ? 6 : k == 18 ? 7 : k == 19 ? 8 : 0; }
+
 constexpr int LDS_RS_OFF = 131072;
 template <class E> __device__ __forceinline__ void run_gemm(LAS unsigned char* lds, const bf16* A, const bf16* Bt, int M, int N, int K, const E& e, const float* ss = nullptr) {
     pg8::Gemm g{A, Bt, M, N, K}; pg8::StaticOrder So; So.init(M, N, (int)gridDim.x, (int)blockIdx.x);
@@ -1245,7 +1289,7 @@
 
 template <int ph> __device__ __forceinline__ void do_phase(const Params& P, LAS unsigned char* lds) {
     unsigned char* ws = P.ws;
-    bf16* xh = (bf16*)(ws + WS_XH); float* ss = (float*)(ws + WS_SS); bf16* yb = (bf16*)(ws + WS_Y); bf16* zb = (bf16*)(ws + WS_Z);
+    bf16* xh = (bf16*)(ws + WS_XH); float* ss = (float*)(ws + WS_SS); bf16* yb = (bf16*)(Y_BASE(P)); bf16* zb = (bf16*)(ws + WS_Z);
     if constexpr (ph == 0) phase_prologue(P, lds);
     else if constexpr (ph == 1) {
         pg8::Gemm g{xh, (const bf16*)(ws + WS_AIN), T, 2816, 1024, (const bf16*)(ws + WS_MEMH), (const bf16*)(ws + WS_XKV)};
@@ -1256,7 +1300,7 @@
         pg8::EpiDual<pg8::EpiInA, pg8::EpiBf<0>> e{{zb, (float*)(ws + WS_BA), (LAS float*)(lds + LDS_RS_OFF)}, {(bf16*)(ws + WS_MEMKV), 4096, nullptr, 1.f}};
         pg8::gemm_phase<pg8::EpiDual<pg8::EpiInA, pg8::EpiBf<0>>, pg8::DualOrder, true, true>(lds, g, So, e); }
     else if constexpr (ph == 2) phase_dna(P, lds);
-    else if constexpr (ph == 3) phase_dnb(P, lds);
+    else if constexpr (ph == 3) { phase_dnb(P, lds); if (TEAM_A && gridDim.x == 256u) { __syncthreads(); phase_pool<true>(P, lds); } }
     else if constexpr (ph == 4) phase_dnc(P, lds);
     else if constexpr (ph == 11) { pg8::EpiInC e{zb, zb + (size_t)T * 1024, (float*)(ws + WS_GATES), (LAS float*)(lds + LDS_RS_OFF)}; run_gemm(lds, xh, (const bf16*)(ws + WS_CIN), T, 2560, 1024, e, ss);   }
     else if constexpr (ph == 12) { const int kvs = (int)blockIdx.x >> 5;
@@ -1264,21 +1308,28 @@
             pg8::Gemm g{zb + (size_t)T * 1024 + (size_t)kvs * KV_KIND, (const bf16*)(ws + (kvs ? WS_CMPV : WS_CMPK)), 8192, 256, 1024}; pg8::StaticOrder So; So.init(8192, 256, (int)gridDim.x, (int)blockIdx.x & 31);
             pg8::gemm_phase<pg8::EpiF32, pg8::StaticOrder, true, true>(lds, g, So, e);
             pg8::Unit u; So.next(0, u);
-            __builtin_amdgcn_fence(__ATOMIC_RELEASE, "agent"); asm volatile("s_waitcnt vmcnt(0)" ::: "memory"); __syncthreads(); __builtin_amdgcn_fence(__ATOMIC_ACQUIRE, "agent"); asm volatile("s_waitcnt vmcnt(0)" ::: "memory");
+            asm volatile("s_waitcnt vmcnt(0)" ::: "memory"); __syncthreads(); if (threadIdx.x < 64) { __builtin_amdgcn_fence(__ATOMIC_ACQUIRE, "agent"); asm volatile("s_waitcnt vmcnt(0)" ::: "memory"); } __syncthreads();
             cmpfin_bg(P, lds, kvs, u.pm); }
-        else { const int gwi = ((int)blockIdx.x - 64) * NWAVES + (int)(threadIdx.x >> 6), ngwi = ((int)gridDim.x - 64) * NWAVES; phase_gates(P, lds, gwi, ngwi); phase_conv_late(P, lds, gwi, ngwi); } }
+        else { const int gwi = ((int)blockIdx.x - 64) * NWAVES + (int)(threadIdx.x >> 6), ngwi = ((int)gridDim.x - 64) * NWAVES;
+            if (TEAM_B && gridDim.x == 256u) phase_gates(P, lds, (((int)blockIdx.x >> 3) - 8) * NWAVES + (int)(threadIdx.x >> 6), 24 * NWAVES, ((int)blockIdx.x & 7) * 256, 256);
+            else phase_gates(P, lds, gwi, ngwi, 0, T / 16);
+            phase_conv_late(P, lds, gwi, ngwi); } }
     else if constexpr (ph == 13) { }
     else if constexpr (ph == 14) phase_nsa(P, lds);
     else if constexpr (ph == 21) phase_final(P);
     else { constexpr int l = ph >= 15 ? 1 : 0, k = ph - (l ? 15 : 5);
         if constexpr (k == 1) {
-            { pg8::EpiBf<0> e{(bf16*)(ws + WS_QXA), 1024, (LAS float*)(lds + LDS_RS_OFF), 1.f}; run_gemm(lds, xh, (const bf16*)(ws + WS_XQ) + (size_t)l * 1048576, T, 1024, 1024, e, ss); } }
-        else if constexpr (k == 2) phase_xatt(P, lds, l);
+            { pg8::EpiBf<0> e{(bf16*)(QXA_BASE(P)), 1024, (LAS float*)(lds + LDS_RS_OFF), 1.f}; run_gemm(lds, xh, (const bf16*)(ws + WS_XQ) + (size_t)l * 1048576, T, 1024, 1024, e, ss); }
+            asm volatile("s_waitcnt vmcnt(0)" ::: "memory"); __syncthreads();
+            if (threadIdx.x < 64) { __builtin_amdgcn_fence(__ATOMIC_ACQUIRE, "agent"); asm volatile("s_waitcnt vmcnt(0)" ::: "memory"); }
+            __syncthreads();
+            { pg8::StaticOrder So; So.init(T, 1024, (int)gridDim.x, (int)blockIdx.x); pg8::Unit u;
+              for (int i = 0; So.next(i, u); ++i) xatt_item(P, lds, l, (u.pm >> 4) * 4 + u.pn, u.pm & 15); } }
+        else if constexpr (k == 2) { }
         else if constexpr (k == 4) { pg8::EpiBf<1> e{(bf16*)(ws + WS_HMID), 4096, (LAS float*)(lds + LDS_RS_OFF), 1.f}; run_gemm(lds, xh, (const bf16*)(ws + WS_F1) + (size_t)l * 4194304, T, 4096, 1024, e, ss); }
         else { const bf16* A = k == 5 ? (const bf16*)(ws + WS_HMID) : yb; constexpr int K = k == 5 ? 4096 : 1024;
             const bf16* Bt = k == 0 ? (const bf16*)(ws + (l ? WS_COUT : WS_AOUT)) : k == 3 ? (const bf16*)(ws + WS_XO) + (size_t)l * 1048576 : (const bf16*)(ws + WS_F2) + (size_t)l * 4194304;
-            if constexpr (ph == 5) { pg8::EpiRes<true> e{xh, ss, P.in[I_X]}; run_gemm(lds, A, Bt, T, 1024, K, e); }
-            else { pg8::EpiRes<false> e{xh, ss, nullptr}; run_gemm(lds, A, Bt, T, 1024, K, e); } } }
+            { pg8::EpiRes<false> e{xh, ss, nullptr}; run_gemm(lds, A, Bt, T, 1024, K, e); } } }
 }
 __global__ void __launch_bounds__(NTHR, 2) trunk_fwd(Params P) {
     extern __shared__ __attribute__((aligned(16))) unsigned char lds_raw[];
@@ -1288,13 +1339,17 @@
 #ifndef PROBE_PH
 #define PROBE_PH -1
 #endif
-    if (threadIdx.x < 2) ((LAS unsigned*)(lds + LDS_CTL_OFF))[threadIdx.x] = 0u;
+    if (threadIdx.x < 4) ((LAS unsigned*)(lds + LDS_CTL_OFF))[threadIdx.x] = 0u;
+    if (threadIdx.x == 0) { const unsigned c = blockIdx.x; (void)__hip_atomic_fetch_or((unsigned*)(P.ws + WS_CTL) + 8960 + 64 * ((c & 7u) * 8u + ((c >> 3) & 7u)), 1u << xb_xcc_id(), __ATOMIC_RELAXED, __HIP_MEMORY_SCOPE_AGENT);
+        (void)__hip_atomic_fetch_or((unsigned*)(P.ws + WS_CTL) + 8960 + 64 * (64u + (c & 7u)), 1u << xb_xcc_id(), __ATOMIC_RELAXED, __HIP_MEMORY_SCOPE_AGENT); }
     __syncthreads();
     const XcdBarrier bar = xcd_barrier_post((unsigned*)(P.ws + WS_CTL), (volatile LAS unsigned*)(lds + LDS_CTL_OFF));
     if (P.ph_lo < 0) grid.sync();
-#define SEAM(k) { xcd_barrier(bar); }
+    const bool grp_ok = gridDim.x == 256u;
+#define SEAM(k) { if (grp_ordinal(k) && grp_ok) grp_barrier<false>(bar.bar, 4u * grp_ordinal(k), (volatile LAS unsigned*)(lds + LDS_CTL_OFF + 8)); \
+                  else if (team_ordinal(k) && grp_ok) grp_barrier<true>(bar.bar, 32u * team_ordinal(k), (volatile LAS unsigned*)(lds + LDS_CTL_OFF + 12)); else xcd_barrier(bar); }
 #define RUN(k) if (lo <= (k) && (k) < hi) { if ((k) == PROBE_PH) { do_phase<(k)>(P, lds); SEAM(k) } do_phase<(k)>(P, lds); if ((k) + 1 < hi) SEAM(k) }
-    RUN(0) RUN(1) RUN(2) RUN(3) RUN(4) RUN(5) RUN(6) RUN(7) RUN(8) RUN(9) RUN(10) RUN(11) RUN(12) RUN(14) RUN(15) RUN(16) RUN(17) RUN(18) RUN(19) RUN(20) RUN(21)
+    RUN(0) RUN(1) RUN(2) RUN(3) RUN(4) RUN(5) RUN(6) RUN(8) RUN(9) RUN(10) RUN(11) RUN(12) RUN(14) RUN(15) RUN(16) RUN(18) RUN(19) RUN(20) RUN(21)
 #undef RUN
 }
 
```

Result: faster. 2.687 ms (median of 3 runs) (-5.3%).
